# Kernel optimization log

Hardware: AMD Instinct MI355X
Metric: run time of the kernel (lower is better)

Reference implementation:

```python
"""Bidirectional hybrid encoder trunk: DEPTH post-norm (DeepNorm) layers, each with
(1) an adaLN-modulated hybrid token mixer made of parallel head groups, [dilated-mixture
ALiBi attention | bidirectional S5 diagonal state space + GLU], concatenated into one output
projection, and (2) an adaLN-modulated squared-ReLU MLP.

Inputs:  x (BATCH, SEQ, D_MODEL) float32, c (BATCH, D_MODEL) float32 conditioning vector,
         plus per-layer parameters stacked on a leading DEPTH axis.
Output:  (BATCH, SEQ, D_MODEL) float32.
"""
import math
import jax, jax.numpy as jnp
from jax import lax

D_MODEL = 2048
BATCH = 4
SEQ = 8192
DEPTH = 4

ATTN_WIDTH = D_MODEL // 2
HEAD_DIM = 64
N_ATTN_HEADS = ATTN_WIDTH // HEAD_DIM
ATTN_PATTERNS = ((128, 1), (512, 4), (2048, 16))
SSM_WIDTH = D_MODEL - ATTN_WIDTH
SSM_GROUP = 16
SSM_STATE = 64
N_SSM_GROUPS = SSM_WIDTH // SSM_GROUP
IN_WIDTH = 3 * ATTN_WIDTH + SSM_WIDTH
D_FF = 4 * D_MODEL
DEEPNORM_ALPHA = (2 * DEPTH) ** 0.25
DEEPNORM_BETA = (8 * DEPTH) ** -0.25
LN_EPS = 1e-5
NEG_BIG = -1e30
STEP_MIN = 1e-3
STEP_MAX = 1e-1


def _layer_norm(x, g, b):
    xf = x.astype(jnp.float32)
    mu = xf.mean(-1, keepdims=True)
    var = jnp.square(xf - mu).mean(-1, keepdims=True)
    y = (xf - mu) * lax.rsqrt(var + LN_EPS) * g.astype(jnp.float32) + b.astype(jnp.float32)
    return y.astype(x.dtype)


def _rms_norm(x, g):
    xf = x.astype(jnp.float32)
    y = xf * lax.rsqrt(jnp.square(xf).mean(-1, keepdims=True) + LN_EPS) * g.astype(jnp.float32)
    return y.astype(x.dtype)


def _alibi_slopes(n_heads):
    return jnp.exp2(-8.0 * jnp.arange(1, n_heads + 1, dtype=jnp.float32) / n_heads)


def _dilated_band_attention(q, k, v, window, dilation):
    '''One (window, dilation) pattern. q,k,v: (B,H,S,hd). Each query t attends to t + j*dilation,
    |j| <= window/(2*dilation). Keys gathered by stride: the sequence is viewed as dilation residue
    classes of length S/dilation, inside which the pattern is a banded window handled in blocks.
    Returns normalised output (B,H,S,hd) float32 and log softmax denominator (B,H,S).'''
    bsz, nh, seq, hd = q.shape
    half = window // (2 * dilation)
    length = seq // dilation
    nb = -(-length // half)
    lp = nb * half

    def strided(t):
        return t.reshape(bsz, nh, length, dilation, hd).transpose(0, 1, 3, 2, 4)

    qs, ks, vs = strided(q), strided(k), strided(v)
    qb = jnp.pad(qs, ((0, 0), (0, 0), (0, 0), (0, lp - length), (0, 0))).reshape(
        bsz, nh, dilation, nb, half, hd)

    def band(t):
        tp = jnp.pad(t, ((0, 0), (0, 0), (0, 0), (half, lp - length + half), (0, 0))).reshape(
            bsz, nh, dilation, nb + 2, half, hd)
        return jnp.concatenate([tp[:, :, :, 0:nb], tp[:, :, :, 1:nb + 1], tp[:, :, :, 2:nb + 2]], axis=-2)

    kb, vb = band(ks), band(vs)
    q_pos = jnp.arange(nb)[:, None] * half + jnp.arange(half)[None, :]
    k_pos = jnp.arange(nb)[:, None] * half - half + jnp.arange(3 * half)[None, :]
    rel = jnp.abs(k_pos[:, None, :] - q_pos[:, :, None])
    valid = (rel <= half) & (k_pos[:, None, :] >= 0) & (k_pos[:, None, :] < length)
    slopes = _alibi_slopes(nh)
    bias = -slopes[:, None, None, None, None] * (rel * dilation).astype(jnp.float32)

    scores = jnp.einsum('bhrnqd,bhrnkd->bhrnqk', qb, kb).astype(jnp.float32) * (hd ** -0.5) + bias
    scores = jnp.where(valid, scores, NEG_BIG)
    m = scores.max(-1, keepdims=True)
    p = jnp.exp(scores - m)
    den = p.sum(-1)
    out = jnp.einsum('bhrnqk,bhrnkd->bhrnqd', p, vb.astype(jnp.float32)) / den[..., None]
    lse = m[..., 0] + jnp.log(den)
    out = out.reshape(bsz, nh, dilation, lp, hd)[:, :, :, :length].transpose(0, 1, 3, 2, 4)
    lse = lse.reshape(bsz, nh, dilation, lp)[..., :length].transpose(0, 1, 3, 2)
    return out.reshape(bsz, nh, seq, hd), lse.reshape(bsz, nh, seq)


def _dilated_mixture_attention(q, k, v):
    '''LongNet mixture of dilations: per position, pattern outputs weighted by their softmax
    denominators (softmax over the patterns' log-sum-exp). q,k,v: (B,H,S,hd).'''
    outs, lses = [], []
    for window, dilation in ATTN_PATTERNS:
        o, l = _dilated_band_attention(q, k, v, window, dilation)
        outs.append(o)
        lses.append(l)
    w = jax.nn.softmax(jnp.stack(lses), axis=0)
    return jnp.einsum('pbhs,pbhsd->bhsd', w, jnp.stack(outs))


def _complex_affine_combine(e1, e2):
    a1r, a1i, b1r, b1i = e1
    a2r, a2i, b2r, b2i = e2
    return (a1r * a2r - a1i * a2i,
            a1r * a2i + a1i * a2r,
            a2r * b1r - a2i * b1i + b2r,
            a2r * b1i + a2i * b1r + b2i)


def _s5_bidirectional(u, lam_re, lam_im, log_step, b_re, b_im, c_re, c_im, d_skip):
    '''u: (B,S,SSM_WIDTH). Groups of SSM_GROUP channels drive one SSM_STATE complex diagonal state
    (MIMO). Forward and backward scans with separate Lambda/step/B/C, summed, plus D*u.'''
    bsz, seq, _ = u.shape
    f32 = jnp.float32
    ug = u.reshape(bsz, seq, N_SSM_GROUPS, SSM_GROUP).astype(f32)
    y = ug * d_skip.reshape(N_SSM_GROUPS, SSM_GROUP).astype(f32)
    for direction in range(2):
        step = jnp.exp(log_step[direction].astype(f32))[:, None]
        lr, li = lam_re[direction].astype(f32), lam_im[direction].astype(f32)
        mag = jnp.exp(lr * step)
        a_re, a_im = mag * jnp.cos(li * step), mag * jnp.sin(li * step)
        den = lr * lr + li * li
        coef_re = ((a_re - 1.0) * lr + a_im * li) / den
        coef_im = (a_im * lr - (a_re - 1.0) * li) / den
        br, bi = b_re[direction].astype(f32), b_im[direction].astype(f32)
        bb_re = coef_re[..., None] * br - coef_im[..., None] * bi
        bb_im = coef_re[..., None] * bi + coef_im[..., None] * br
        bu_re = jnp.einsum('bsgc,gpc->bsgp', ug, bb_re)
        bu_im = jnp.einsum('bsgc,gpc->bsgp', ug, bb_im)
        shape = bu_re.shape
        elems = (jnp.broadcast_to(a_re, shape), jnp.broadcast_to(a_im, shape), bu_re, bu_im)
        _, _, x_re, x_im = lax.associative_scan(_complex_affine_combine, elems,
                                                reverse=(direction == 1), axis=1)
        y = (y + jnp.einsum('bsgp,gcp->bsgc', x_re, c_re[direction].astype(f32))
             - jnp.einsum('bsgp,gcp->bsgc', x_im, c_im[direction].astype(f32)))
    return y.reshape(bsz, seq, SSM_WIDTH).astype(u.dtype)


def _hybrid_mixer(h, w_in, lam_re, lam_im, log_step, b_re, b_im, c_re, c_im, d_skip,
                  w_glu, b_glu, g_attn, g_ssm, w_out):
    bsz, seq, _ = h.shape
    proj = h @ w_in
    q = proj[..., :ATTN_WIDTH]
    k = proj[..., ATTN_WIDTH:2 * ATTN_WIDTH]
    v = proj[..., 2 * ATTN_WIDTH:3 * ATTN_WIDTH]
    u = proj[..., 3 * ATTN_WIDTH:]

    def heads(t):
        return t.reshape(bsz, seq, N_ATTN_HEADS, HEAD_DIM).transpose(0, 2, 1, 3)

    attn = _dilated_mixture_attention(heads(q), heads(k), heads(v))
    attn = attn.transpose(0, 2, 1, 3).reshape(bsz, seq, ATTN_WIDTH).astype(h.dtype)

    ssm = jax.nn.gelu(_s5_bidirectional(u, lam_re, lam_im, log_step, b_re, b_im, c_re, c_im, d_skip))
    ssm = ssm * jax.nn.sigmoid(ssm @ w_glu + b_glu)

    merged = jnp.concatenate([_rms_norm(attn, g_attn), _rms_norm(ssm, g_ssm)], axis=-1)
    return merged @ w_out


def setup_inputs(seed: int = 0) -> dict:
    key = jax.random.key(seed)
    ks = jax.random.split(key, 24)
    f32 = jnp.float32

    def nrm(k, shape, s):
        return s * jax.random.normal(k, shape, f32)

    lam_shape = (DEPTH, 2, N_SSM_GROUPS, SSM_STATE)
    return {
        'x': nrm(ks[0], (BATCH, SEQ, D_MODEL), 1.0),
        'c': nrm(ks[1], (BATCH, D_MODEL), 1.0),
        'w_ada': nrm(ks[2], (DEPTH, D_MODEL, 6 * D_MODEL), 0.1 * D_MODEL ** -0.5),
        'b_ada': nrm(ks[3], (DEPTH, 6 * D_MODEL), 0.01),
        'w_in': nrm(ks[4], (DEPTH, D_MODEL, IN_WIDTH), D_MODEL ** -0.5),
        'ssm_lam_re': -0.5 * jnp.exp(nrm(ks[5], lam_shape, 0.05)),
        'ssm_lam_im': jnp.pi * jnp.arange(SSM_STATE, dtype=f32) + nrm(ks[6], lam_shape, 0.01),
        'ssm_log_step': jax.random.uniform(ks[7], (DEPTH, 2, N_SSM_GROUPS), f32,
                                           math.log(STEP_MIN), math.log(STEP_MAX)),
        'ssm_b_re': nrm(ks[8], (DEPTH, 2, N_SSM_GROUPS, SSM_STATE, SSM_GROUP), 0.5),
        'ssm_b_im': nrm(ks[9], (DEPTH, 2, N_SSM_GROUPS, SSM_STATE, SSM_GROUP), 0.5),
        'ssm_c_re': nrm(ks[10], (DEPTH, 2, N_SSM_GROUPS, SSM_GROUP, SSM_STATE), (2 * SSM_STATE) ** -0.5),
        'ssm_c_im': nrm(ks[11], (DEPTH, 2, N_SSM_GROUPS, SSM_GROUP, SSM_STATE), (2 * SSM_STATE) ** -0.5),
        'ssm_d': nrm(ks[12], (DEPTH, SSM_WIDTH), 1.0),
        'w_glu': nrm(ks[13], (DEPTH, SSM_WIDTH, SSM_WIDTH), SSM_WIDTH ** -0.5),
        'b_glu': nrm(ks[14], (DEPTH, SSM_WIDTH), 0.01),
        'g_attn': 1.0 + nrm(ks[15], (DEPTH, ATTN_WIDTH), 0.02),
        'g_ssm': 1.0 + nrm(ks[16], (DEPTH, SSM_WIDTH), 0.02),
        'w_out': nrm(ks[17], (DEPTH, D_MODEL, D_MODEL), DEEPNORM_BETA * D_MODEL ** -0.5),
        'ln1_g': 1.0 + nrm(ks[18], (DEPTH, D_MODEL), 0.02),
        'ln1_b': nrm(ks[19], (DEPTH, D_MODEL), 0.02),
        'w_mlp1': nrm(ks[20], (DEPTH, D_MODEL, D_FF), D_MODEL ** -0.5),
        'w_mlp2': nrm(ks[21], (DEPTH, D_FF, D_MODEL), DEEPNORM_BETA * D_FF ** -0.5),
        'ln2_g': 1.0 + nrm(ks[22], (DEPTH, D_MODEL), 0.02),
        'ln2_b': nrm(ks[23], (DEPTH, D_MODEL), 0.02),
    }


def reference(x, c, w_ada, b_ada, w_in, ssm_lam_re, ssm_lam_im, ssm_log_step, ssm_b_re, ssm_b_im,
              ssm_c_re, ssm_c_im, ssm_d, w_glu, b_glu, g_attn, g_ssm, w_out, ln1_g, ln1_b,
              w_mlp1, w_mlp2, ln2_g, ln2_b):
    cond = jax.nn.silu(c)
    for layer in range(DEPTH):
        mods = cond @ w_ada[layer] + b_ada[layer]
        sh1, sc1, g1, sh2, sc2, g2 = jnp.split(mods[:, None, :], 6, axis=-1)
        h = x * (1.0 + sc1) + sh1
        mix = _hybrid_mixer(h, w_in[layer], ssm_lam_re[layer], ssm_lam_im[layer], ssm_log_step[layer],
                            ssm_b_re[layer], ssm_b_im[layer], ssm_c_re[layer], ssm_c_im[layer],
                            ssm_d[layer], w_glu[layer], b_glu[layer], g_attn[layer], g_ssm[layer],
                            w_out[layer])
        x = _layer_norm(DEEPNORM_ALPHA * x + (1.0 + g1) * mix, ln1_g[layer], ln1_b[layer])
        h = x * (1.0 + sc2) + sh2
        ff = jnp.square(jax.nn.relu(h @ w_mlp1[layer])) @ w_mlp2[layer]
        x = _layer_norm(DEEPNORM_ALPHA * x + (1.0 + g2) * ff, ln2_g[layer], ln2_b[layer])
    return x
```

## Files before the change

kernel.hip:

```cpp
#include <hip/hip_runtime.h>
#include <cstdio>
#include <cstdint>
#define GAS __attribute__((address_space(1)))
typedef const __attribute__((address_space(4))) unsigned long long* kargp_t;
__device__ __forceinline__ kargp_t karg() { kargp_t kp = (kargp_t)__builtin_amdgcn_kernarg_segment_ptr(); asm volatile("" : "+s"(kp)); return kp; }
__device__ __forceinline__ const float* IN(int i) { return (const float*)(const GAS float*)karg()[i]; }
__device__ __forceinline__ float* OUTP() { return (float*)(GAS float*)karg()[24]; }
__device__ __forceinline__ unsigned char* WSP() { return (unsigned char*)(GAS unsigned char*)karg()[25]; }
#define WSB(T, off) ((T*)(WSP() + (off)))
namespace pg8 {
#define PG8_LAS __attribute__((address_space(3)))
typedef unsigned short bf16_t;
typedef short bf16x8 __attribute__((ext_vector_type(8)));
typedef float f32x4 __attribute__((ext_vector_type(4)));
typedef unsigned u32x4 __attribute__((ext_vector_type(4)));
constexpr int BM = 256, BK = 64, HALF = 128, HTB = HALF * BK * 2  , STAGE_BYTES = 8 * HTB, NXCD = 8;

__host__ __device__ __forceinline__ int lds_byte(int r, int c) { const int st = (r >> 4) * 2 + (c >> 5), rr = r & 15, cc = c & 31, ob = rr * 64 + cc * 2; return st * 1024 + (ob ^ (((ob >> 9) & 1) << 5)); }
__host__ __device__ __forceinline__ void stage_rc(int b, int& R, int& C) { const int st = b / 1024, sb = b % 1024, swz = sb ^ (((sb >> 9) & 1) << 5); R = (st >> 1) * 16 + swz / 64; C = (st & 1) * 32 + (swz % 64) / 2; }
__host__ __device__ __forceinline__ int perm32(int rho) { const int n = rho >> 4, i = rho & 15; return 8 * (i >> 2) + 4 * n + (i & 3); }

struct Unit { int pm, pn; };
struct Gemm { const bf16_t* A; const bf16_t* Bt; int K; int ars, aks, ldb; };
__host__ __device__ __forceinline__ Gemm gemm_rm(const bf16_t* A, const bf16_t* Bt, int K) { return Gemm{A, Bt, K, K, 16, K}; }

struct StaticOrder {
    int nM, nN, nwg, G, c, WGM;
    __host__ __device__ void init(int M, int N, int G_, int c_, int wgm = 4) { nM = M / BM; nN = N / BM; nwg = nM * nN; G = G_; c = c_; WGM = wgm; }
    __host__ __device__ bool next(int i, Unit& u) const {
        const long L = (long)i * G + c; if (L >= nwg) return false;
        int wgid = (int)L; { const int q = nwg / NXCD, r = nwg % NXCD, xcd = wgid % NXCD, off = wgid / NXCD; wgid = (xcd < r ? xcd * (q + 1) : r * (q + 1) + (xcd - r) * q) + off; }
        const int nig = WGM * nN, gid = wgid / nig, fm = gid * WGM, gsz = (nM - fm) < WGM ? (nM - fm) : WGM;
        u.pm = fm + ((wgid % nig) % gsz); u.pn = (wgid % nig) / gsz; return true;
    }
    __device__ __forceinline__ void a_ready(const Unit&) const {}
    __device__ __forceinline__ void done(const Unit&) const {}
};

__device__ __forceinline__ unsigned cvt_pk_bf16(float lo, float hi) { unsigned r; asm volatile("v_cvt_pk_bf16_f32 %0, %1, %2" : "=v"(r) : "v"(lo), "v"(hi)); return r; }
typedef float f32x2 __attribute__((ext_vector_type(2)));
template <int ACT> struct EpiBf16 {
    static constexpr bool PERM = true, AFTER_DRAIN = false; static constexpr bool MIDK = false;
    bf16_t* O; int ldc; int split_cols; size_t split_stride; float scale0;
    __device__ __forceinline__ void operator()(const f32x4 (&acc)[2][2][4][2], const Unit& u, int wr, int wc, int fr, int fq) const {
        const int row0 = u.pm * BM + wr * 64 + fr; int colt = u.pn * BM; bf16_t* base = O;
        float sc = 1.f; if (split_cols) { const int t = colt / split_cols; base += (size_t)t * split_stride; colt -= t * split_cols; if (t == 0) sc = scale0; }
        const int col0 = colt + wc * 32 + 8 * fq;
#pragma unroll
        for (int ai = 0; ai < 2; ++ai)
#pragma unroll
            for (int m = 0; m < 4; ++m) { bf16_t* rowp = base + (size_t)(row0 + ai * HALF + m * 16) * ldc + col0;
#pragma unroll
                for (int bj = 0; bj < 2; ++bj) { f32x4 v0 = acc[ai][bj][m][0], v1 = acc[ai][bj][m][1];
                    if (ACT == 2) {
#pragma unroll
                        for (int e = 0; e < 4; ++e) { const float a = fmaxf(v0[e], 0.f), b = fmaxf(v1[e], 0.f); v0[e] = a * a; v1[e] = b * b; } }
                    v0 = v0 * sc; v1 = v1 * sc; u32x4 w; w.x = cvt_pk_bf16(v0[0], v0[1]); w.y = cvt_pk_bf16(v0[2], v0[3]); w.z = cvt_pk_bf16(v1[0], v1[1]); w.w = cvt_pk_bf16(v1[2], v1[3]);
                    *(u32x4*)(rowp + bj * HALF) = w; } }
    }
};
__device__ __forceinline__ float bf_lo(unsigned w) { return __uint_as_float(w << 16); }
__device__ __forceinline__ float bf_hi(unsigned w) { return __uint_as_float(w & 0xffff0000u); }
typedef _Float16 f16x8 __attribute__((ext_vector_type(8)));
__device__ __forceinline__ u32x4 pack_f16x8(const f32x4& a, const f32x4& b) { f16x8 h = {(_Float16)a[0], (_Float16)a[1], (_Float16)a[2], (_Float16)a[3], (_Float16)b[0], (_Float16)b[1], (_Float16)b[2], (_Float16)b[3]}; return __builtin_bit_cast(u32x4, h); }
__device__ __forceinline__ void unpack_f16x8(const u32x4& w, f32x4& a, f32x4& b) { const f16x8 h = __builtin_bit_cast(f16x8, w); a = (f32x4){(float)h[0], (float)h[1], (float)h[2], (float)h[3]}; b = (f32x4){(float)h[4], (float)h[5], (float)h[6], (float)h[7]}; }
template <bool MIX> struct EpiResidT {
    static constexpr bool PERM = true, AFTER_DRAIN = false; static constexpr bool MIDK = MIX;
    int l, sub;
    size_t mods_off, stats_off, yb_off, ssq_off; int ldc, gstride, rows_per_batch; float alpha;
    size_t cnt_off;
    PG8_LAS unsigned char* gtab;
    __device__ __forceinline__ void midk(f32x4 (&acc)[2][2][4][2], const Unit& u, int wr, int wc, int fr, int fq) const {
        const f32x2* rf = (const f32x2*)(WSP() + ssq_off); const int row0 = u.pm * BM + wr * 64 + fr;
        float ratio[8];
#pragma unroll
        for (int i = 0; i < 8; ++i) ratio[i] = rf[row0 + (i >> 2) * HALF + (i & 3) * 16].x;
#pragma unroll
        for (int i = 0; i < 8; ++i)
#pragma unroll
            for (int bj = 0; bj < 2; ++bj)
#pragma unroll
                for (int n = 0; n < 2; ++n) acc[i >> 2][bj][i & 3][n] = acc[i >> 2][bj][i & 3][n] * ratio[i];
    }
    __device__ __forceinline__ void gain_table(const Unit& u) const {
        int tid = threadIdx.x; asm volatile("" : "+v"(tid));
        const int w = __builtin_amdgcn_readfirstlane(tid >> 6), lane = tid & 63;
        if (w < 3) {
            const int b = (u.pm * BM) / rows_per_batch; const int ll = sub == 0 ? (l > 0 ? l - 1 : 0) : l;
            const float* src = w == 0 ? (const float*)(WSP() + mods_off) + (size_t)l * 4 * gstride + (sub == 0 ? 2 : 5) * ldc + (size_t)b * gstride
                             : (w == 1 ? IN(sub == 0 ? 22 : 18) + (size_t)ll * ldc : IN(sub == 0 ? 23 : 19) + (size_t)ll * ldc);
            __builtin_amdgcn_global_load_lds((const unsigned*)(src + u.pn * BM + 4 * lane), (PG8_LAS unsigned*)(gtab + w * 1024), 16, 0, 0);
        }
    }
    __device__ __forceinline__ void count_in(const Unit& u) const {
        if (threadIdx.x == 0) __hip_atomic_fetch_add((GAS unsigned*)(WSP() + cnt_off) + (l * 2 + sub) * 128 + u.pm, 1u, __ATOMIC_RELAXED, __HIP_MEMORY_SCOPE_AGENT); }
    __device__ __forceinline__ void operator()(const f32x4 (&acc)[2][2][4][2], const Unit& u, int wr, int wc, int fr, int fq) const {
        const int row0 = u.pm * BM + wr * 64 + fr, col0 = u.pn * BM + wc * 32 + 8 * fq;
        const int b = (u.pm * BM) / rows_per_batch;
        const bool first = (l == 0 && sub == 0);
        bf16_t* YB = (bf16_t*)(WSP() + yb_off);
        const float* gate = (const float*)(WSP() + mods_off) + (size_t)l * 4 * gstride + (sub == 0 ? 2 : 5) * ldc;
        const float* stats = (const float*)(WSP() + stats_off);
        const int ll = sub == 0 ? (l > 0 ? l - 1 : 0) : l;
        const float* lg = IN(sub == 0 ? 22 : 18) + (size_t)ll * ldc; const float* lb = IN(sub == 0 ? 23 : 19) + (size_t)ll * ldc;
        const PG8_LAS float* tb = (const PG8_LAS float*)(gtab) + (wc * 32 + 8 * fq);
        constexpr int NL = MIX ? 8 : 6, NS = 4;
        const f32x2* rfp = (const f32x2*)(WSP() + ssq_off);
        u32x4 wq[2][2][2]; f32x2 stq[2][2]; f32x2 rfq[2][2];
#define EPI_ISSUE(aq_, buf_) do { _Pragma("unroll") for (int mm = 0; mm < 2; ++mm) { const int r_ = row0 + ((aq_) >> 1) * HALF + (((aq_) & 1) * 2 + mm) * 16; \
            const bf16_t* p_ = YB + (size_t)r_ * ldc + col0; const float* sp2_ = stats + 2 * (size_t)r_; \
            asm volatile("global_load_dwordx4 %0, %1, off" : "=&v"(wq[buf_][mm][0]) : "v"(p_) : "memory"); \
            asm volatile("global_load_dwordx4 %0, %1, off offset:256" : "=&v"(wq[buf_][mm][1]) : "v"(p_) : "memory"); \
            asm volatile("global_load_dwordx2 %0, %1, off" : "=&v"(stq[buf_][mm]) : "v"(sp2_) : "memory"); \
            if constexpr (MIX) { const f32x2* rp_ = rfp + r_; asm volatile("global_load_dwordx2 %0, %1, off" : "=&v"(rfq[buf_][mm]) : "v"(rp_) : "memory"); } } } while (0)
#define EPI_WAIT(n_, buf_) do { if constexpr (MIX) asm volatile("s_waitcnt vmcnt(%8)" : "+v"(wq[buf_][0][0]), "+v"(wq[buf_][0][1]), "+v"(wq[buf_][1][0]), "+v"(wq[buf_][1][1]), "+v"(stq[buf_][0]), "+v"(stq[buf_][1]), "+v"(rfq[buf_][0]), "+v"(rfq[buf_][1]) : "n"(n_) : "memory"); \
            else asm volatile("s_waitcnt vmcnt(%6)" : "+v"(wq[buf_][0][0]), "+v"(wq[buf_][0][1]), "+v"(wq[buf_][1][0]), "+v"(wq[buf_][1][1]), "+v"(stq[buf_][0]), "+v"(stq[buf_][1]) : "n"(n_) : "memory"); } while (0)
        EPI_ISSUE(0, 0); EPI_ISSUE(1, 1);
#pragma unroll
        for (int aq = 0; aq < 4; ++aq) { const int ai = aq >> 1, mb_ = (aq & 1) * 2, cb = aq & 1;
            if (aq == 0) { if (cb == 0) EPI_WAIT(NL, 0); } else if (aq == 3) { EPI_WAIT(NS, 1); } else { if (cb == 0) EPI_WAIT(NS + NL, 0); else EPI_WAIT(NS + NL, 1); }
#pragma unroll
            for (int mm = 0; mm < 2; ++mm) { const int m = mb_ + mm; const int r = row0 + ai * HALF + m * 16; const size_t off = (size_t)r * ldc + col0;
                const float mean = first ? 0.f : stq[cb][mm].x, rstd = first ? 1.f : stq[cb][mm].y; float rsm = 1.f; if constexpr (MIX) rsm = rfq[cb][mm].y;
#pragma unroll
                for (int bj = 0; bj < 2; ++bj) { f32x4 xv[2], y[2]; unpack_f16x8(wq[cb][mm][bj], xv[0], xv[1]);
#pragma unroll
                    for (int n = 0; n < 2; ++n) { const f32x4 gv_ = *(const PG8_LAS f32x4*)(tb + bj * HALF + n * 4) + 1.0f;
                        f32x4 gm_ = {alpha, alpha, alpha, alpha}, bt_ = {0.f, 0.f, 0.f, 0.f};
                        if (!first) { gm_ = *(const PG8_LAS f32x4*)(tb + 256 + bj * HALF + n * 4) * alpha; bt_ = *(const PG8_LAS f32x4*)(tb + 512 + bj * HALF + n * 4) * alpha; }
                        y[n] = ((xv[n] - mean) * rstd) * gm_ + bt_ + gv_ * (acc[ai][bj][m][n] * rsm); }
                    { const u32x4 pk_ = pack_f16x8(y[0], y[1]); bf16_t* sp_ = YB + off + bj * HALF;
                      asm volatile("global_store_dwordx4 %0, %1, off sc1\n\ts_nop 1" :: "v"(sp_), "v"(pk_) : "memory"); } } }
            if (aq + 2 < 4) { if (cb == 0) EPI_ISSUE(aq + 2, 0); else EPI_ISSUE(aq + 2, 1); } }
#undef EPI_ISSUE
#undef EPI_WAIT
    }
};

template <class E> struct has_cnt { static constexpr bool v = false; };
template <bool MIX> struct has_cnt<EpiResidT<MIX>> { static constexpr bool v = true; };
template <class E> struct has_gtab { static constexpr bool v = false; };
template <bool MIX> struct has_gtab<EpiResidT<MIX>> { static constexpr bool v = true; };

struct EpiQKVU {
    static constexpr bool PERM = true, AFTER_DRAIN = false; static constexpr bool MIDK = false;
    bf16_t* O; size_t split_stride; float scale0; bf16_t* UX; int nchunk;
    __device__ __forceinline__ void operator()(const f32x4 (&acc)[2][2][4][2], const Unit& u, int wr, int wc, int fr, int fq) const {
        const int row0 = u.pm * BM + wr * 64 + fr; const int t = (u.pn * BM) >> 10; const int colt = (u.pn * BM) & 1023;
        const float sc = (t == 0) ? scale0 : 1.f;
        const int col0 = colt + wc * 32 + 8 * fq;
#pragma unroll
        for (int ai = 0; ai < 2; ++ai)
#pragma unroll
            for (int m = 0; m < 4; ++m) { const int r = row0 + ai * HALF + m * 16;
#pragma unroll
                for (int bj = 0; bj < 2; ++bj) { f32x4 v0 = acc[ai][bj][m][0] * sc, v1 = acc[ai][bj][m][1] * sc;
                    u32x4 w; w.x = cvt_pk_bf16(v0[0], v0[1]); w.y = cvt_pk_bf16(v0[2], v0[3]); w.z = cvt_pk_bf16(v1[0], v1[1]); w.w = cvt_pk_bf16(v1[2], v1[3]);
                    const int col = col0 + bj * HALF;
                    bf16_t* p = (t == 0) ? O + (size_t)r * 1024 + col
                              : (t < 3) ? O + (size_t)t * split_stride + ((size_t)(col >> 6) * (split_stride >> 10) + r) * 64 + (col & 63)
                                        : UX + ((size_t)(col >> 4) * nchunk + (r >> 5)) * 768 + (r & 31) * 16 + (col & 15);
                    *(u32x4*)p = w; } }
    }
};
struct EpiStateF32 {
    static constexpr bool PERM = false, AFTER_DRAIN = false; static constexpr bool MIDK = false;
    float* C;
    __device__ __forceinline__ void operator()(const f32x4 (&acc)[2][2][4][2], const Unit& u, int wr, int wc, int fr, int fq) const {
        const int row0 = u.pm * BM + wr * 64 + fr, col0 = wc * 32 + 4 * fq;
#pragma unroll
        for (int ai = 0; ai < 2; ++ai)
#pragma unroll
            for (int m = 0; m < 4; ++m) { float* rowp = C + (size_t)(row0 + ai * HALF + m * 16) * 256 + col0;
#pragma unroll
                for (int bj = 0; bj < 2; ++bj)
#pragma unroll
                    for (int n = 0; n < 2; ++n) *(f32x4*)(rowp + bj * HALF + n * 16) = acc[ai][bj][m][n]; }
    }
};
__device__ __forceinline__ float gelu_tanh_f(float x) { const float z = 0.7978845608028654f * (x + 0.044715f * x * x * x); return x * __builtin_amdgcn_rcpf(1.f + __expf(-2.f * z)); }
struct EpiSsmY {
    static constexpr bool PERM = true, AFTER_DRAIN = false; static constexpr bool MIDK = false;
    bf16_t* O;
    __device__ __forceinline__ void operator()(const f32x4 (&acc)[2][2][4][2], const Unit& u, int wr, int wc, int fr, int fq) const {
        const int row0 = u.pm * BM + wr * 64 + fr, col0 = (u.pn & 1) * BM + wc * 32 + 8 * fq;
#pragma unroll
        for (int ai = 0; ai < 2; ++ai)
#pragma unroll
            for (int m = 0; m < 4; ++m) { bf16_t* rowp = O + (size_t)(row0 + ai * HALF + m * 16) * 512 + col0;
#pragma unroll
                for (int bj = 0; bj < 2; ++bj) { const f32x4 v0 = acc[ai][bj][m][0], v1 = acc[ai][bj][m][1];
                    u32x4 w; w.x = cvt_pk_bf16(gelu_tanh_f(v0[0]), gelu_tanh_f(v0[1])); w.y = cvt_pk_bf16(gelu_tanh_f(v0[2]), gelu_tanh_f(v0[3]));
                    w.z = cvt_pk_bf16(gelu_tanh_f(v1[0]), gelu_tanh_f(v1[1])); w.w = cvt_pk_bf16(gelu_tanh_f(v1[2]), gelu_tanh_f(v1[3]));
                    *(u32x4*)(rowp + bj * HALF) = w; } }
    }
};
struct EpiGluG {
    static constexpr bool PERM = true, AFTER_DRAIN = false; static constexpr bool MIDK = false;
    const bf16_t* S; size_t gstride; bf16_t* O; int ldo; int ocol; const float* bias; float* ssq;
    __device__ __forceinline__ void operator()(const f32x4 (&acc)[2][2][4][2], const Unit& u, int wr, int wc, int fr, int fq) const {
        const int row0 = u.pm * BM + wr * 64 + fr; const int col0 = u.pn * BM + wc * 32 + 8 * fq;
        f32x4 bv[2][2];
#pragma unroll
        for (int bj = 0; bj < 2; ++bj)
#pragma unroll
            for (int n = 0; n < 2; ++n) bv[bj][n] = *(const f32x4*)(bias + col0 + bj * HALF + 4 * n);
        const bf16_t* __restrict__ Sr = S; bf16_t* __restrict__ Or = O;
#pragma unroll
        for (int ai = 0; ai < 2; ++ai) {
            u32x4 sv[4][2]; float sq[4] = {0.f, 0.f, 0.f, 0.f};
#pragma unroll
            for (int m = 0; m < 4; ++m) { const size_t r = (size_t)(row0 + ai * HALF + m * 16);
#pragma unroll
                for (int bj = 0; bj < 2; ++bj) { const int col = col0 + bj * HALF; sv[m][bj] = *(const u32x4*)(Sr + (size_t)(col >> 4) * gstride + r * 16 + (col & 15)); } }
#pragma unroll
            for (int m = 0; m < 4; ++m) { const size_t r = (size_t)(row0 + ai * HALF + m * 16);
#pragma unroll
                for (int bj = 0; bj < 2; ++bj) { const f32x4 z0 = acc[ai][bj][m][0] + bv[bj][0], z1 = acc[ai][bj][m][1] + bv[bj][1];
                    const int col = col0 + bj * HALF; const u32x4 w_ = sv[m][bj];
                    float s[8] = {bf_lo(w_.x), bf_hi(w_.x), bf_lo(w_.y), bf_hi(w_.y), bf_lo(w_.z), bf_hi(w_.z), bf_lo(w_.w), bf_hi(w_.w)};
                    float o[8];
#pragma unroll
                    for (int e = 0; e < 4; ++e) { o[e] = s[e] * __builtin_amdgcn_rcpf(1.f + __expf(-z0[e])); o[4 + e] = s[4 + e] * __builtin_amdgcn_rcpf(1.f + __expf(-z1[e])); }
                    u32x4 w; w.x = cvt_pk_bf16(o[0], o[1]); w.y = cvt_pk_bf16(o[2], o[3]); w.z = cvt_pk_bf16(o[4], o[5]); w.w = cvt_pk_bf16(o[6], o[7]);
#pragma unroll
                    for (int e2 = 0; e2 < 8; ++e2) sq[m] += o[e2] * o[e2];
                    *(u32x4*)(Or + r * ldo + ocol + col) = w; } }
#pragma unroll
            for (int m = 0; m < 4; ++m) { float q = sq[m]; q += __shfl_xor(q, 16); q += __shfl_xor(q, 32);
                if (fq == 0) ssq[(size_t)(row0 + ai * HALF + m * 16) * 16 + 4 * u.pn + wc] = q; }
            asm volatile("" ::: "memory"); }
    }
};
struct GroupOrder {
    int nMg, nNg, nwg, G, c;
    __host__ __device__ void init(int ngroups, int nMg_, int nNg_, int G_, int c_) { nMg = nMg_; nNg = nNg_; nwg = ngroups * nMg_ * nNg_; G = G_; c = c_; }
    __host__ __device__ bool next(int i, Unit& u) const {
        const long L = (long)i * G + c; if (L >= nwg) return false;
        const int per = nMg * nNg, g = (int)L / per, r = (int)L % per;
        u.pm = g * nMg + r / nNg; u.pn = g * nNg + r % nNg; return true;
    }
    __device__ __forceinline__ void a_ready(const Unit&) const {}
    __device__ __forceinline__ void done(const Unit&) const {}
};

template <class Epi, class Sched, bool ALIGN_EPI = false, bool SP2 = false>
__device__ __forceinline__ void gemm_phase(PG8_LAS unsigned char* lds, const Gemm g, const Sched& S, const Epi& E) {
    int tid_ = threadIdx.x; asm volatile("" : "+v"(tid_));
    const int tid = tid_, wid = __builtin_amdgcn_readfirstlane(tid >> 6), lane = tid & 63, wr = wid >> 2, wc = wid & 3, fr = lane & 15, fq = lane >> 4;
    const int K = g.K, nt = K / BK;
    unsigned voffA[2], voffB[2];
#pragma unroll
    for (int i = 0; i < 2; ++i) { int R, C; stage_rc(tid * 16 + i * 8192, R, C); const int Rb = Epi::PERM ? ((R & ~31) + perm32(R & 31)) : R;
        voffA[i] = (unsigned)(R * g.ars + (C >> 4) * g.aks + (C & 15)) * 2u; voffB[i] = (unsigned)(Rb * g.ldb + C) * 2u; }
    const size_t kstepA = (size_t)g.aks * 8, kstepB = (size_t)(BK * 2);
    const size_t hstepA = (size_t)HALF * g.ars * 2, hstepB = (size_t)HALF * g.ldb * 2;
    const size_t tstepA = 2 * hstepA, tstepB = 2 * hstepB;
    const unsigned ldsw = (unsigned)wid * 1024u;
    const int aoff = lds_byte(wr * 64 + fr, fq * 8), boff = lds_byte(wc * 32 + fr, fq * 8);
#define PG8_SA(b, h) (((b) * 2 + (h)) * HTB)
#define PG8_SB(b, h) ((4 + (b) * 2 + (h)) * HTB)
#define PG8_STAGE(bufoff, gbase, voff) do { _Pragma("unroll") for (int _i = 0; _i < 2; ++_i) \
        __builtin_amdgcn_global_load_lds((const unsigned*)((const char*)(gbase) + (voff)[_i]), (PG8_LAS unsigned*)(lds + (bufoff) + ldsw + _i * 8192), 16, 0, 0); } while (0)
#define PG8_LDA(dst, b, h) do { _Pragma("unroll") for (int m = 0; m < 4; ++m) _Pragma("unroll") for (int k = 0; k < 2; ++k) dst[m][k] = *(const PG8_LAS bf16x8*)(lds + PG8_SA(b, h) + aoff + m * 2048 + k * 1024); } while (0)
#define PG8_LDB(dst, b, h) do { _Pragma("unroll") for (int n = 0; n < 2; ++n) _Pragma("unroll") for (int k = 0; k < 2; ++k) dst[n][k] = *(const PG8_LAS bf16x8*)(lds + PG8_SB(b, h) + boff + n * 2048 + k * 1024); } while (0)
#define PG8_MMA(ai, bj, At, Bt) do { __builtin_amdgcn_s_setprio(1); _Pragma("unroll") for (int m = 0; m < 4; ++m) _Pragma("unroll") for (int n = 0; n < 2; ++n) _Pragma("unroll") for (int k = 0; k < 2; ++k) \
        acc[ai][bj][m][n] = __builtin_amdgcn_mfma_f32_16x16x32_bf16(Bt[n][k], At[m][k], acc[ai][bj][m][n], 0, 0, 0); __builtin_amdgcn_s_setprio(0); } while (0)
#define PG8_WAIT_V(n) asm volatile("s_waitcnt vmcnt(" #n ")" ::: "memory")
#define PG8_WAIT_L(n) asm volatile("s_waitcnt lgkmcnt(" #n ")" ::: "memory")
#define PG8_BAR __builtin_amdgcn_s_barrier()
#define PG8_SCHED __builtin_amdgcn_sched_barrier(0)
    Unit cur, nxt, prv; int ui = 0;
    if (!S.next(0, cur)) return;
    prv = cur;
    bf16x8 At[4][2], B0[2][2], B1[2][2];
    const char* cA = (const char*)g.A + (size_t)cur.pm * tstepA; const char* cB = (const char*)g.Bt + (size_t)cur.pn * tstepB;
    S.a_ready(cur);
    if constexpr (SP2) {
        PG8_STAGE(PG8_SB(0, 0), cB, voffB); PG8_STAGE(PG8_SB(0, 1), cB + hstepB, voffB); PG8_STAGE(PG8_SA(0, 0), cA, voffA); PG8_STAGE(PG8_SA(0, 1), cA + hstepA, voffA);
        if (wr == 1) PG8_BAR;
        PG8_WAIT_V(2); PG8_BAR;
        PG8_STAGE(PG8_SB(1, 0), cB + kstepB, voffB); PG8_STAGE(PG8_SA(1, 0), cA + kstepA, voffA); PG8_STAGE(PG8_SB(1, 1), cB + hstepB + kstepB, voffB);
        PG8_WAIT_V(6); PG8_BAR;
    } else {
        PG8_STAGE(PG8_SB(0, 0), cB, voffB); PG8_STAGE(PG8_SA(0, 0), cA, voffA); PG8_STAGE(PG8_SB(0, 1), cB + hstepB, voffB); PG8_STAGE(PG8_SA(0, 1), cA + hstepA, voffA);
        if (wr == 1) PG8_BAR;
        PG8_WAIT_V(4); PG8_BAR;
        PG8_STAGE(PG8_SB(1, 0), cB + kstepB, voffB); PG8_STAGE(PG8_SA(1, 0), cA + kstepA, voffA); PG8_STAGE(PG8_SB(1, 1), cB + hstepB + kstepB, voffB);
        PG8_WAIT_V(6); PG8_BAR;
    }
    for (;;) {
        const bool has_next = S.next(ui + 1, nxt);
        f32x4 acc[2][2][4][2];
#pragma unroll
        for (int a = 0; a < 2; ++a)
#pragma unroll
            for (int b = 0; b < 2; ++b)
#pragma unroll
                for (int m = 0; m < 4; ++m)
#pragma unroll
                    for (int n = 0; n < 2; ++n) acc[a][b][m][n] = (f32x4){0.f, 0.f, 0.f, 0.f};
        const char* nA = has_next ? (const char*)g.A + (size_t)nxt.pm * tstepA : cA; const char* nB = has_next ? (const char*)g.Bt + (size_t)nxt.pn * tstepB : cB;
#pragma unroll 1
        for (int kh = 0; kh < 2; ++kh) {
        for (int t = kh * (nt >> 1); t < (kh + 1) * (nt >> 1); t += 2) {
            const bool last = (t == nt - 2);
            const char* a1 = cA + (size_t)(t + 1) * kstepA;
            const char* a2 = last ? nA : cA + (size_t)(t + 2) * kstepA; const char* b2 = last ? nB : cB + (size_t)(t + 2) * kstepB;
            const char* a3 = a2 + kstepA; const char* b3 = b2 + kstepB;
            if (last && has_next) S.a_ready(nxt);
            if constexpr (has_gtab<Epi>::v) { if (last) E.gain_table(cur); }
            if constexpr (SP2) {
            PG8_LDB(B0, 0, 0); PG8_LDB(B1, 0, 1); PG8_SCHED; PG8_LDA(At, 0, 0); PG8_STAGE(PG8_SA(1, 1), a1 + hstepA, voffA);
            PG8_WAIT_V(8); PG8_WAIT_L(0); PG8_BAR; PG8_MMA(0, 0, At, B0); PG8_MMA(0, 1, At, B1); PG8_BAR; PG8_SCHED;
            PG8_LDA(At, 0, 1); PG8_STAGE(PG8_SB(0, 0), b2, voffB); PG8_STAGE(PG8_SB(0, 1), b2 + hstepB, voffB); PG8_STAGE(PG8_SA(0, 0), a2, voffA);
            PG8_WAIT_V(8); PG8_WAIT_L(0); PG8_BAR; PG8_MMA(1, 0, At, B0); PG8_MMA(1, 1, At, B1); PG8_BAR; PG8_SCHED;
            PG8_LDB(B0, 1, 0); PG8_LDB(B1, 1, 1); PG8_SCHED; PG8_LDA(At, 1, 0); PG8_STAGE(PG8_SA(0, 1), a2 + hstepA, voffA);
            PG8_WAIT_V(8); PG8_WAIT_L(0); PG8_BAR; PG8_MMA(0, 0, At, B0); PG8_MMA(0, 1, At, B1); PG8_BAR; PG8_SCHED;
            PG8_LDA(At, 1, 1); PG8_STAGE(PG8_SB(1, 0), b3, voffB); PG8_STAGE(PG8_SB(1, 1), b3 + hstepB, voffB); PG8_STAGE(PG8_SA(1, 0), a3, voffA);
            PG8_WAIT_V(8); PG8_WAIT_L(0); PG8_BAR; PG8_MMA(1, 0, At, B0); PG8_MMA(1, 1, At, B1); PG8_BAR; PG8_SCHED;
            } else {
            PG8_LDB(B0, 0, 0); PG8_SCHED; PG8_LDA(At, 0, 0); PG8_STAGE(PG8_SA(1, 1), a1 + hstepA, voffA);
            PG8_WAIT_L(8); PG8_BAR; PG8_WAIT_L(0); PG8_MMA(0, 0, At, B0); PG8_BAR; PG8_SCHED;
            PG8_LDB(B1, 0, 1); PG8_STAGE(PG8_SB(0, 0), b2, voffB);
            PG8_BAR; PG8_WAIT_L(0); PG8_MMA(0, 1, At, B1); PG8_BAR;
            PG8_LDA(At, 0, 1); PG8_STAGE(PG8_SA(0, 0), a2, voffA);
            PG8_BAR; PG8_WAIT_L(0); PG8_MMA(1, 0, At, B0); PG8_BAR; PG8_SCHED;
            PG8_STAGE(PG8_SB(0, 1), b2 + hstepB, voffB);
            PG8_WAIT_V(6); PG8_BAR; PG8_MMA(1, 1, At, B1); PG8_BAR;
            PG8_LDB(B0, 1, 0); PG8_SCHED; PG8_LDA(At, 1, 0); PG8_STAGE(PG8_SA(0, 1), a2 + hstepA, voffA);
            PG8_WAIT_L(8); PG8_BAR; PG8_WAIT_L(0); PG8_MMA(0, 0, At, B0); PG8_BAR; PG8_SCHED;
            PG8_LDB(B1, 1, 1); PG8_STAGE(PG8_SB(1, 0), b3, voffB);
            PG8_BAR; PG8_WAIT_L(0); PG8_MMA(0, 1, At, B1); PG8_BAR;
            PG8_LDA(At, 1, 1); PG8_STAGE(PG8_SA(1, 0), a3, voffA);
            PG8_BAR; PG8_WAIT_L(0); PG8_MMA(1, 0, At, B0); PG8_BAR; PG8_SCHED;
            PG8_STAGE(PG8_SB(1, 1), b3 + hstepB, voffB);
            PG8_WAIT_V(6); PG8_BAR; PG8_MMA(1, 1, At, B1); PG8_BAR;
            }
        }
        if constexpr (Epi::MIDK) { if (kh == 0) E.midk(acc, cur, wr, wc, fr, fq); }
        }
        if constexpr (ALIGN_EPI) { if (wr == 0) PG8_BAR; }
        if constexpr (has_cnt<Epi>::v) { if (ui > 0) E.count_in(prv); prv = cur; }
        if constexpr (!Epi::AFTER_DRAIN) { E(acc, cur, wr, wc, fr, fq); S.done(cur); }
        if (!has_next) break;
        cur = nxt; cA = nA; cB = nB; ++ui;
        if constexpr (ALIGN_EPI) { if (wr == 1) PG8_BAR; }
    }
    PG8_WAIT_V(0);
    if constexpr (!ALIGN_EPI) { if (wr == 0) PG8_BAR; }
    PG8_BAR;
    if constexpr (has_cnt<Epi>::v) E.count_in(cur);
    static_assert(!Epi::AFTER_DRAIN, "after-drain epilogues are not supported by this body");
#undef PG8_SA
#undef PG8_SB
#undef PG8_STAGE
#undef PG8_LDA
#undef PG8_LDB
#undef PG8_MMA
#undef PG8_WAIT_V
#undef PG8_WAIT_L
#undef PG8_BAR
#undef PG8_SCHED
}
}
constexpr int NWAVES = 8;
constexpr int BATCH = 4, SEQ = 8192, DM = 2048, DEPTH = 4;
constexpr int M = BATCH * SEQ;
constexpr int AW = 1024, NH = 16, HD = 64;
constexpr int SW = 1024, SG = 16, SP = 64, NG = 64;
constexpr int INW = 4096, FF = 8192, NMOD = 6 * DM;
constexpr float LN_EPS = 1e-5f;
constexpr float ALPHA = 1.681792830507429f;

constexpr size_t MiB = 1u << 20;
constexpr size_t WS_CTL = 0, CTL_ZERO_BYTES = 1 * MiB;
constexpr size_t WS_RF = 512 * 1024;
constexpr size_t WS_MODS = 1 * MiB;
constexpr size_t WS_STATS = 1 * MiB + 768 * 1024;
constexpr size_t WS_WIN = 2 * MiB;
constexpr size_t WS_WGLU = WS_WIN + 64 * MiB;
constexpr size_t WS_WOUT = WS_WGLU + 8 * MiB;
constexpr size_t WS_W1 = WS_WOUT + 32 * MiB;
constexpr size_t WS_W2 = WS_W1 + 128 * MiB;
constexpr size_t WS_H = WS_W2 + 128 * MiB;
constexpr size_t WS_YB = WS_H + 128 * MiB;
constexpr size_t WS_MRG = WS_YB + 128 * MiB;
constexpr size_t WS_BIG = WS_MRG + 128 * MiB;
constexpr size_t WS_QKV = WS_BIG, WS_UX = WS_BIG + 192 * MiB, WS_S = WS_BIG + 288 * MiB, WS_YACT = WS_BIG + 352 * MiB  , WS_HID = WS_BIG;
constexpr size_t WS_BST = WS_BIG + 512 * MiB;
constexpr size_t WS_WY = WS_BST + 64 * MiB;
constexpr size_t WS_SSQP = WS_WY + 192 * MiB;
constexpr size_t WS_END = WS_SSQP + 4 * MiB;
constexpr size_t WS_LNCNT = 768 * 1024, WS_LNQ = 768 * 1024 + 8192;
constexpr int CW_BAR = 4096;

constexpr int RING_OFF = 0, RING_BYTES = 131072;
constexpr int LDS_BYTES = 163840;
constexpr int LDSCTL_OFF = LDS_BYTES - 1024, MISC_OFF = LDSCTL_OFF + 320;

#define LAS __attribute__((address_space(3)))
typedef unsigned short bf16;
typedef unsigned v4u __attribute__((ext_vector_type(4)));
typedef float f32x4 __attribute__((ext_vector_type(4)));
typedef short bf16x8 __attribute__((ext_vector_type(8)));
typedef GAS unsigned gu32;
typedef GAS unsigned long long gu64;
#define RLX_AGENT __ATOMIC_RELAXED, __HIP_MEMORY_SCOPE_AGENT
#define LDS_WAIT() asm volatile("s_waitcnt lgkmcnt(0)" ::: "memory")
__device__ __forceinline__ unsigned f2bf(float f) { unsigned u = __builtin_bit_cast(unsigned, f); return (u + 0x7fffu + ((u >> 16) & 1u)) >> 16; }
__device__ __forceinline__ unsigned pk2(float lo, float hi) { return f2bf(lo) | (f2bf(hi) << 16); }

#define XB_TMO      128
#define XB_XCNT(j)  (256  + 64 * (j))
#define XB_XSUB(j)  (1280 + 64 * (j))
#define XB_XGEN(j)  (2304 + 64 * (j))
#define XB_TOP      3328
#define XB_TOPGEN   3392
#define XCD_BAR_WORDS 3456
#define XB_SPIN_CAP (1u << 18)

__device__ __forceinline__ unsigned xb_ld(unsigned* p)              { return __hip_atomic_load(p, __ATOMIC_RELAXED, __HIP_MEMORY_SCOPE_AGENT); }
__device__ __forceinline__ unsigned xb_add(unsigned* p, unsigned v) { return __hip_atomic_fetch_add(p, v, __ATOMIC_RELAXED, __HIP_MEMORY_SCOPE_AGENT); }
__device__ __forceinline__ unsigned xb_xcc_id() { return (unsigned)__builtin_amdgcn_s_getreg((3 << 11) | 20) & 0xFu; }
#define XB_SPIN(cond, bar) do { unsigned _sp = 0; while (cond) { __builtin_amdgcn_s_sleep(1); \
    if ((++_sp & 255u) == 0u) { if (xb_ld(&(bar)[XB_TMO])) break; if (_sp > XB_SPIN_CAP) { atomicAdd(&(bar)[XB_TMO], 1u); break; } } } } while (0)

struct XcdBarrier {
    unsigned* bar; unsigned x;
    volatile LAS unsigned* st;
};

__device__ __forceinline__ XcdBarrier xcd_barrier_post(unsigned* bar, volatile LAS unsigned* st) {
    XcdBarrier b; b.bar = bar; b.x = xb_xcc_id(); b.st = st;
    if (threadIdx.x == 0) (void)xb_add(&bar[XB_XCNT(b.x)], 1u);
    return b;
}
__device__ __forceinline__ void xcd_barrier_complete(unsigned* bar, unsigned x, unsigned& nloc, unsigned& nx) {
    const unsigned G = gridDim.x * gridDim.y * gridDim.z;
    unsigned sum, cnt, mine, sp = 0u;
    for (;;) {
        sum = 0u; cnt = 0u; mine = 0u;
#pragma unroll
        for (unsigned j = 0; j < 16; ++j) { const unsigned c = xb_ld(&bar[XB_XCNT(j)]); sum += c; cnt += (c > 0u) ? 1u : 0u; mine = (j == x) ? c : mine; }
        if (sum == G) break;
        __builtin_amdgcn_s_sleep(1);
        if ((++sp & 255u) == 0u) { if (xb_ld(&bar[XB_TMO])) break; if (sp > XB_SPIN_CAP) { atomicAdd(&bar[XB_TMO], 1u); break; } }
    }
    nloc = mine > 0u ? mine : 1u; nx = cnt > 0u ? cnt : 1u;
}

__device__ __forceinline__ void xcd_barrier(const XcdBarrier& b) {
    asm volatile("s_waitcnt vmcnt(0)" ::: "memory");
    __syncthreads();
    if (threadIdx.x == 0) {
        unsigned* bar = b.bar;
        __builtin_amdgcn_s_waitcnt(0);
        unsigned nloc = b.st[0], nx = b.st[1];
        if (nloc == 0u) { xcd_barrier_complete(bar, b.x, nloc, nx); b.st[0] = nloc; b.st[1] = nx; }
        const unsigned old = xb_add(&bar[XB_XSUB(b.x)], 1u);
        const unsigned gen = old / nloc;
        if (old + 1u == (gen + 1u) * nloc) {
            __builtin_amdgcn_fence(__ATOMIC_RELEASE, "agent");
            asm volatile("s_waitcnt vmcnt(0)" ::: "memory");
            const unsigned og = xb_add(&bar[XB_TOP], 1u);
            const unsigned tg = og / nx;
            if (og + 1u == (tg + 1u) * nx) xb_add(&bar[XB_TOPGEN], 1u);
            else XB_SPIN(xb_ld(&bar[XB_TOPGEN]) == tg, bar);
            __builtin_amdgcn_fence(__ATOMIC_ACQUIRE, "agent");
            xb_add(&bar[XB_XGEN(b.x)], 1u);
            asm volatile("s_waitcnt vmcnt(0)" ::: "memory");
        } else {
            XB_SPIN(xb_ld(&bar[XB_XGEN(b.x)]) == gen, bar);
            __builtin_amdgcn_fence(__ATOMIC_ACQUIRE, "agent");
            asm volatile("s_waitcnt vmcnt(0)" ::: "memory");
        }
    }
    __syncthreads();
}
__device__ __forceinline__ int opaque_tid() { int t = threadIdx.x; asm volatile("" : "+v"(t)); return t; }
__device__ __forceinline__ float wave_sum(float v) {
#pragma unroll
    for (int o = 1; o < 64; o <<= 1) v += __shfl_xor(v, o);
    return v;
}
template <int CTRL> __device__ __forceinline__ float dpp_mov_(float v) { return __uint_as_float((unsigned)__builtin_amdgcn_update_dpp(0, (int)__float_as_uint(v), CTRL, 0xF, 0xF, true)); }
__device__ __forceinline__ float wave_sum_fast(float v) {
    v += dpp_mov_<0xB1>(v); v += dpp_mov_<0x4E>(v); v += dpp_mov_<0x141>(v); v += dpp_mov_<0x140>(v);
    { auto r = __builtin_amdgcn_permlane16_swap(__float_as_uint(v), __float_as_uint(v), false, false); v = __uint_as_float(r[0]) + __uint_as_float(r[1]); }
    { auto r = __builtin_amdgcn_permlane32_swap(__float_as_uint(v), __float_as_uint(v), false, false); v = __uint_as_float(r[0]) + __uint_as_float(r[1]); }
    return v;
}
__device__ __forceinline__ void p0_transpose_item(const float* W, int K, int N, bf16* WT, LAS float* scr, int item, int lane, const float* ga = nullptr, const float* gs = nullptr) {
    const int nblk = N / 32, kb = item / nblk, nb = item % nblk, k0 = 64 * kb, n0 = 32 * nb;
    float wv[32];
#pragma unroll
    for (int i = 0; i < 32; ++i) wv[i] = W[(size_t)(k0 + 2 * i + (lane >> 5)) * N + n0 + (lane & 31)];
#pragma unroll
    for (int i = 0; i < 32; ++i) { const int k = k0 + 2 * i + (lane >> 5); const float gk = ga ? (k < 1024 ? ga[k] : gs[k - 1024]) : 1.f; scr[(2 * i + (lane >> 5)) * 33 + (lane & 31)] = wv[i] * gk; }
    LDS_WAIT(); asm volatile("" ::: "memory");
    const int c = lane & 7;
#pragma unroll
    for (int j = 0; j < 4; ++j) { const int n = (lane >> 3) + 8 * j; const LAS float* s = scr + (8 * c) * 33 + n;
        v4u o; o.x = pk2(s[0 * 33], s[1 * 33]); o.y = pk2(s[2 * 33], s[3 * 33]); o.z = pk2(s[4 * 33], s[5 * 33]); o.w = pk2(s[6 * 33], s[7 * 33]);
        *(GAS v4u*)(WT + (size_t)(n0 + n) * K + k0 + 8 * c) = o; }
    LDS_WAIT(); asm volatile("" ::: "memory");
}
struct Ptrs {
    const float* in[24]; float* out; unsigned char* ws;
};

__device__ __forceinline__ void p0_weights(LAS unsigned char* lds, int gw, int ngw, int wave) {
    const int lane = opaque_tid() & 63;
    LAS float* scr = (LAS float*)(lds + RING_OFF + wave * 16384);
    constexpr int I_IN = (DM / 64) * (INW / 32), I_GLU = (SW / 64) * (SW / 32), I_OUT = (DM / 64) * (DM / 32), I_1 = (DM / 64) * (FF / 32), I_2 = (FF / 64) * (DM / 32);
    constexpr int PER_LAYER = I_IN + I_GLU + I_OUT + I_1 + I_2;
    for (int it = gw; it < DEPTH * PER_LAYER; it += ngw) {
        const int l = it / PER_LAYER; int r = it % PER_LAYER;
        if (r < I_IN) { p0_transpose_item(IN(4) + (size_t)l * DM * INW, DM, INW, (bf16*)(WSP() + WS_WIN) + (size_t)l * INW * DM, scr, r, lane); continue; } r -= I_IN;
        if (r < I_GLU) { p0_transpose_item(IN(13) + (size_t)l * SW * SW, SW, SW, (bf16*)(WSP() + WS_WGLU) + (size_t)l * SW * SW, scr, r, lane); continue; } r -= I_GLU;
        if (r < I_OUT) { p0_transpose_item(IN(17) + (size_t)l * DM * DM, DM, DM, (bf16*)(WSP() + WS_WOUT) + (size_t)l * DM * DM, scr, r, lane, IN(15) + (size_t)l * AW, IN(16) + (size_t)l * SW); continue; } r -= I_OUT;
        if (r < I_1) { p0_transpose_item(IN(20) + (size_t)l * DM * FF, DM, FF, (bf16*)(WSP() + WS_W1) + (size_t)l * FF * DM, scr, r, lane); continue; } r -= I_1;
        p0_transpose_item(IN(21) + (size_t)l * FF * DM, FF, DM, (bf16*)(WSP() + WS_W2) + (size_t)l * DM * FF, scr, r, lane);
    }
}
__device__ __forceinline__ void p0_mods(LAS unsigned char* lds, int wave) {
    const int tid = opaque_tid(), lane = tid & 63;
    LAS float* cond = (LAS float*)(lds);
    LAS float* part = (LAS float*)(lds + 32768);
    const float* c = IN(1);
    for (int i = tid; i < BATCH * DM; i += NWAVES * 64) { const float v = c[i]; cond[i] = v / (1.f + __expf(-v)); }
    __syncthreads();
    float* mods = (float*)(WSP() + WS_MODS);
    constexpr int NCH = NMOD / 128;
    for (int it = blockIdx.x; it < DEPTH * NCH; it += gridDim.x) {
        const int l = it / NCH, n0 = (it % NCH) * 128;
        const float* W = IN(2) + (size_t)l * DM * NMOD + n0 + 4 * (lane & 31);
        const int kbase = wave * 256 + (lane >> 5);
        f32x4 a0 = {0.f, 0.f, 0.f, 0.f}, a1 = a0, a2 = a0, a3 = a0;
#pragma unroll 8
        for (int i = 0; i < 128; ++i) { const int k = kbase + 2 * i; const f32x4 w = *(const f32x4*)(W + (size_t)k * NMOD);
            a0 += w * cond[k]; a1 += w * cond[DM + k]; a2 += w * cond[2 * DM + k]; a3 += w * cond[3 * DM + k]; }
        const int slot = wave * 2 + (lane >> 5), cc = 4 * (lane & 31);
        *(LAS f32x4*)(part + (slot * 4 + 0) * 128 + cc) = a0; *(LAS f32x4*)(part + (slot * 4 + 1) * 128 + cc) = a1;
        *(LAS f32x4*)(part + (slot * 4 + 2) * 128 + cc) = a2; *(LAS f32x4*)(part + (slot * 4 + 3) * 128 + cc) = a3;
        __syncthreads();
        { const int b = tid >> 7, col = tid & 127; float s = 0.f;
#pragma unroll
          for (int sl = 0; sl < 16; ++sl) s += part[(sl * 4 + b) * 128 + col];
          mods[((size_t)l * BATCH + b) * NMOD + n0 + col] = s + IN(3)[(size_t)l * NMOD + n0 + col]; }
        __syncthreads();
    }
}
__device__ __forceinline__ void row_mod_pass(const float* X, bf16* H, bf16* YB, const float* mods_l  , int sh_off, int sc_off, int gw, int ngw) {
    const int lane = opaque_tid() & 63;
    for (int r = gw; r < M; r += ngw) {
        const int b = r / SEQ; const float* mb = mods_l + (size_t)b * NMOD;
        const float* xr = X + (size_t)r * DM; bf16* hr = H + (size_t)r * DM; bf16* yr = YB + (size_t)r * DM;
#pragma unroll
        for (int j = 0; j < 8; ++j) { const int col = 4 * (64 * j + lane);
            const f32x4 v = *(const f32x4*)(xr + col), sc = *(const f32x4*)(mb + sc_off + col), sh = *(const f32x4*)(mb + sh_off + col);
            const f32x4 h = v * (sc + 1.0f) + sh;
            uint2 o; o.x = pk2(h[0], h[1]); o.y = pk2(h[2], h[3]); *(uint2*)(hr + col) = o;
            { typedef _Float16 f16x4 __attribute__((ext_vector_type(4))); const f16x4 y = {(_Float16)v[0], (_Float16)v[1], (_Float16)v[2], (_Float16)v[3]}; *(uint2*)(yr + col) = __builtin_bit_cast(uint2, y); } }
    }
}
__device__ __forceinline__ void ln_row_math(int r, int lane, const v4u (&w)[4], bf16* H, float* XO, float* stats, const float* lg, const float* lb, const float* mods_l, int sh_off, int sc_off) {
    float v[4][8]; float s = 0.f;
#pragma unroll
    for (int j = 0; j < 4; ++j) {
        { f32x4 a_, b_; pg8::unpack_f16x8(w[j], a_, b_); v[j][0] = a_[0]; v[j][1] = a_[1]; v[j][2] = a_[2]; v[j][3] = a_[3]; v[j][4] = b_[0]; v[j][5] = b_[1]; v[j][6] = b_[2]; v[j][7] = b_[3]; }
#pragma unroll
        for (int e = 0; e < 8; ++e) s += v[j][e]; }
    const float mean = wave_sum_fast(s) * (1.f / DM); float s2 = 0.f;
#pragma unroll
    for (int j = 0; j < 4; ++j)
#pragma unroll
        for (int e = 0; e < 8; ++e) { v[j][e] -= mean; s2 += v[j][e] * v[j][e]; }
    const float rstd = 1.f / sqrtf(wave_sum_fast(s2) * (1.f / DM) + LN_EPS);
    if (lane == 0) { *(float2*)(stats + 2 * (size_t)r) = make_float2(mean, rstd); }
    const int b = r / SEQ; const float* mb = mods_l ? mods_l + (size_t)b * NMOD : nullptr; bf16* hr = H + (size_t)r * DM;
#pragma unroll
    for (int j = 0; j < 4; ++j) { const int col = 8 * (64 * j + lane);
        f32x4 x[2];
#pragma unroll
        for (int q = 0; q < 2; ++q) { const f32x4 vv = {v[j][4 * q], v[j][4 * q + 1], v[j][4 * q + 2], v[j][4 * q + 3]}; x[q] = vv * rstd * *(const f32x4*)(lg + col + 4 * q) + *(const f32x4*)(lb + col + 4 * q); }
        if (XO) { *(f32x4*)(XO + (size_t)r * DM + col) = x[0]; *(f32x4*)(XO + (size_t)r * DM + col + 4) = x[1]; }
        if (mb) { f32x4 h[2];
#pragma unroll
            for (int q = 0; q < 2; ++q) h[q] = x[q] * (*(const f32x4*)(mb + sc_off + col + 4 * q) + 1.0f) + *(const f32x4*)(mb + sh_off + col + 4 * q);
            v4u o; o.x = pk2(h[0][0], h[0][1]); o.y = pk2(h[0][2], h[0][3]); o.z = pk2(h[1][0], h[1][1]); o.w = pk2(h[1][2], h[1][3]); *(v4u*)(hr + col) = o; } }
}
__device__ __forceinline__ void ln_rows4_sc1(const bf16* YB, bf16* H, float* XO, float* stats, const float* lg, const float* lb, const float* mods_l, int sh_off, int sc_off, int r0) {
    const int lane = opaque_tid() & 63;
    v4u w[4][4];
#pragma unroll
    for (int k = 0; k < 4; ++k)
#pragma unroll
        for (int j = 0; j < 4; ++j) { const bf16* p = YB + (size_t)(r0 + k) * DM + 8 * (64 * j + lane); asm volatile("global_load_dwordx4 %0, %1, off sc1" : "=&v"(w[k][j]) : "v"(p) : "memory"); }
    asm volatile("s_waitcnt vmcnt(0)" : "+v"(w[0][0]), "+v"(w[0][1]), "+v"(w[0][2]), "+v"(w[0][3]), "+v"(w[1][0]), "+v"(w[1][1]), "+v"(w[1][2]), "+v"(w[1][3]),
                                         "+v"(w[2][0]), "+v"(w[2][1]), "+v"(w[2][2]), "+v"(w[2][3]), "+v"(w[3][0]), "+v"(w[3][1]), "+v"(w[3][2]), "+v"(w[3][3]) :: "memory");
#pragma unroll
    for (int k = 0; k < 4; ++k) ln_row_math(r0 + k, lane, w[k], H, XO, stats, lg, lb, mods_l, sh_off, sc_off);
}
__device__ __forceinline__ void ln_queue_pass(LAS unsigned char* lds, int inst, const bf16* YB, bf16* H, float* XO, float* stats, const float* lg, const float* lb, const float* mods_l, int sh_off, int sc_off, int G) {
    typedef GAS unsigned gu32_;
    gu32_* q = (gu32_*)(WSP() + WS_LNQ) + inst * 64; gu32_* cnt = (gu32_*)(WSP() + WS_LNCNT) + inst * 128;
    volatile LAS unsigned* bc = (volatile LAS unsigned*)(lds + LDSCTL_OFF + 1008);
    const int tid = opaque_tid(), wave = tid >> 6;
    for (unsigned it = 0;; ++it) {
        if (tid == 0) { const unsigned hp = __hip_atomic_fetch_add(q, 1u, __ATOMIC_RELAXED, __HIP_MEMORY_SCOPE_AGENT);
            if (hp < 1024u) { const unsigned n = hp >> 3; unsigned panel = n;
                if (G == 256) { const unsigned i = n >> 5, rem = n & 31u; panel = 4u * ((rem >> 2) * 4u + i) + (rem & 3u); }
                for (unsigned spins = 0; __hip_atomic_load(cnt + panel, __ATOMIC_RELAXED, __HIP_MEMORY_SCOPE_AGENT) != 8u && spins < (1u << 24); ++spins) __builtin_amdgcn_s_sleep(4);
                bc[it & 1u] = panel * 256u + (hp & 7u) * 32u; }
            else bc[it & 1u] = 0xFFFFFFFFu; }
        __syncthreads();
        const unsigned rb = bc[it & 1u];
        if (rb == 0xFFFFFFFFu) break;
        ln_rows4_sc1(YB, H, XO, stats, lg, lb, mods_l, sh_off, sc_off, (int)rb + wave * 4);
    }
}
__device__ __forceinline__ void row_factor_pass(const float* SSQP  , float* RF  , int gtid0, int ngt) {
    const int gtid = gtid0 + opaque_tid();
    for (int r = gtid; r < M; r += ngt) {
        float sa = 0.f, ss = 0.f;
#pragma unroll
        for (int j = 0; j < 4; ++j) { const f32x4 a = *(const f32x4*)(SSQP + (size_t)r * 16 + 4 * j), s = *(const f32x4*)(SSQP + ((size_t)M + r) * 16 + 4 * j);
            sa += (a[0] + a[1]) + (a[2] + a[3]); ss += (s[0] + s[1]) + (s[2] + s[3]); }
        const float va = sa * (1.f / AW) + LN_EPS, vs = ss * (1.f / SW) + LN_EPS;
        *(float2*)(RF + 2 * (size_t)r) = make_float2(sqrtf(vs / va), 1.0f / sqrtf(vs));
    }
}
namespace at3 {
typedef short bf16x8 __attribute__((ext_vector_type(8)));
typedef short s16x4 __attribute__((ext_vector_type(4)));
typedef short v4i16_t __attribute__((ext_vector_type(4)));
typedef float f32x4 __attribute__((ext_vector_type(4)));
typedef float f32x2_t __attribute__((ext_vector_type(2))); typedef __bf16 bf16x2_t __attribute__((ext_vector_type(2)));
__device__ __forceinline__ unsigned cvtpk(float lo, float hi) { f32x2_t v = {lo, hi}; bf16x2_t b = __builtin_convertvector(v, bf16x2_t); return __builtin_bit_cast(unsigned, b); }
#define AT_LAS __attribute__((address_space(3)))
#define WG_BAR() asm volatile("s_waitcnt lgkmcnt(0)\n\ts_barrier" ::: "memory")
constexpr int NSTG = 27, NS1 = 5, NS2 = 11, NSLOT2 = 21;
constexpr int KROW = 144, KIMG = 32 * KROW, SUBI = 1056, VIMG = 4 * SUBI, WIMG = KIMG + VIMG;
constexpr int OLW = 68;
constexpr int LDS_OL = 8 * WIMG, LDS_ML = LDS_OL + 256 * OLW * 4, LDS_LL = LDS_ML + 1024, LDS_ATT_END = LDS_LL + 1024;
constexpr float QSCALE = 0.125f * 1.4426950408889634f;
constexpr float THR = 8.f;
__host__ __device__ constexpr int p2_pi(int t) { return t < 9 ? 0 : 1; }
__host__ __device__ constexpr int pi_d(int pi) { return pi == 0 ? 16 : (pi == 1 ? 4 : 1); }
__host__ __device__ constexpr int p2_mt(int t) { return t < 9 ? 16 * t : 16 * (t - 9); }
struct UnitCtx { const char* Kb; const char* Vb; const char* Qb; char* Ob; float* Sq; int T0; };
struct LaneK { unsigned voffR[3]; float jfb0[3]; int lane; };
__device__ __forceinline__ float lane_max16(float x) { auto r = __builtin_amdgcn_permlane16_swap(__float_as_uint(x), __float_as_uint(x), false, false); return fmaxf(__uint_as_float(r[0]), __uint_as_float(r[1])); }
__device__ __forceinline__ float lane_max32(float x) { auto r = __builtin_amdgcn_permlane32_swap(__float_as_uint(x), __float_as_uint(x), false, false); return fmaxf(__uint_as_float(r[0]), __uint_as_float(r[1])); }
template <int S> struct StageInfo {
    static constexpr bool P1 = S < NS1;
    static constexpr int ls = P1 ? S : (S - NS1) % NS2;
    static constexpr int setB = P1 ? 0 : (S - NS1) / NS2;
    static constexpr int slot(int hh) { return 2 * ls + hh; }
};
template <int S> __device__ __forceinline__ void issue_stage(const UnitCtx& c, int wave, const LaneK& L, v4u (&kf)[4], v4u (&vf)[4]) {
    typedef StageInfo<S> SI;
#pragma unroll
    for (int cc = 0; cc < 4; ++cc) {
        long tok; int pi;
        if constexpr (SI::P1) { pi = 2; tok = c.T0 + 32 * wave - 64 + 32 * SI::ls + 8 * cc; }
        else { const int t = (SI::slot(cc >> 1) < NSLOT2) ? SI::slot(cc >> 1) : SI::slot(0); pi = p2_pi(t); const int d = pi_d(pi);
               tok = c.T0 + 2 * wave + SI::setB - 64 * d + d * (p2_mt(t) + 8 * (cc & 1)); }
        const long off = tok * (HD * 2);
        kf[cc] = *(const v4u*)(c.Kb + off + L.voffR[pi]); vf[cc] = *(const v4u*)(c.Vb + off + L.voffR[pi]); }
}
__device__ __forceinline__ void write_images(AT_LAS unsigned char* img, int lane, const v4u (&kf)[4], const v4u (&vf)[4]) {
    AT_LAS unsigned char* kp = img + (lane >> 3) * KROW + (lane & 7) * 16;
    AT_LAS unsigned char* vp = img + KIMG + ((lane & 7) >> 1) * SUBI + (lane >> 3) * 32 + (lane & 1) * 16;
#pragma unroll
    for (int cc = 0; cc < 4; ++cc) { *(AT_LAS v4u*)(kp + cc * 8 * KROW) = kf[cc]; *(AT_LAS v4u*)(vp + cc * 256) = vf[cc]; }
}
__device__ __forceinline__ void read_kfrag(const AT_LAS unsigned char* img, int lane, bf16x8 (&ka)[4]) {
    const AT_LAS unsigned char* p = img + (lane & 15) * KROW + (lane >> 4) * 16;
#pragma unroll
    for (int hh = 0; hh < 2; ++hh) { ka[2 * hh] = *(const AT_LAS bf16x8*)(p + hh * 16 * KROW); ka[2 * hh + 1] = *(const AT_LAS bf16x8*)(p + hh * 16 * KROW + 64); }
}
__device__ __forceinline__ void read_vfrag(const AT_LAS unsigned char* img, int lane, bf16x8 (&va)[4]) {
    const AT_LAS unsigned char* vb = img + KIMG + (4 * (lane >> 4) + ((lane & 15) >> 2)) * 32 + 8 * (lane & 3);
#pragma unroll
    for (int cc = 0; cc < 4; ++cc) {
        const s16x4 lo = __builtin_bit_cast(s16x4, __builtin_amdgcn_ds_read_tr16_b64_v4i16((AT_LAS v4i16_t*)(vb + cc * SUBI)));
        const s16x4 hi = __builtin_bit_cast(s16x4, __builtin_amdgcn_ds_read_tr16_b64_v4i16((AT_LAS v4i16_t*)(vb + cc * SUBI + 512)));
        va[cc] = (bf16x8){lo[0], lo[1], lo[2], lo[3], hi[0], hi[1], hi[2], hi[3]}; }
}
__device__ __forceinline__ bf16x8 softmax_step(const bf16x8 (&ka)[4], const bf16x8 (&qf)[2], const float (&jf0)[2], const float (&jc)[2], const bool (&have)[2], const float (&bsv)[2],
                                               const float (&jlo)[2], const float (&jhi)[2], f32x4 (&oacc)[4], float& m_run, float& l_run) {
    const f32x4 z = {0.f, 0.f, 0.f, 0.f};
    float s[8];
#pragma unroll
    for (int hh = 0; hh < 2; ++hh) {
        if (have[hh]) {
            f32x4 st = __builtin_amdgcn_mfma_f32_16x16x32_bf16(ka[2 * hh], qf[0], z, 0, 0, 0); st = __builtin_amdgcn_mfma_f32_16x16x32_bf16(ka[2 * hh + 1], qf[1], st, 0, 0, 0);
#pragma unroll
            for (int e = 0; e < 4; ++e) { const float jf = jf0[hh] + (jc[hh] + (float)e); const bool valid = (jf >= jlo[hh]) && (jf <= jhi[hh]);
                s[4 * hh + e] = valid ? __builtin_fmaf(-bsv[hh], __builtin_fabsf(jf), st[e]) : -__builtin_inff(); }
        } else {
#pragma unroll
            for (int e = 0; e < 4; ++e) s[4 * hh + e] = -__builtin_inff(); } }
    float mx = fmaxf(fmaxf(fmaxf(s[0], s[1]), fmaxf(s[2], s[3])), fmaxf(fmaxf(s[4], s[5]), fmaxf(s[6], s[7])));
    mx = lane_max16(mx); mx = lane_max32(mx);
    if (__any(mx > m_run + THR)) {
        const float mn = fmaxf(m_run, mx), alpha = __builtin_amdgcn_exp2f(m_run - mn); m_run = mn; l_run *= alpha;
#pragma unroll
        for (int cc = 0; cc < 4; ++cc) oacc[cc] = oacc[cc] * alpha; }
    float p[8]; float ps = 0.f;
#pragma unroll
    for (int k = 0; k < 8; ++k) { p[k] = __builtin_amdgcn_exp2f(s[k] - m_run); ps += p[k]; }
    l_run += ps;
    unsigned pw[4] = {cvtpk(p[0], p[1]), cvtpk(p[2], p[3]), cvtpk(p[4], p[5]), cvtpk(p[6], p[7])};
    return __builtin_bit_cast(bf16x8, *(const v4u*)pw);
}
struct WaveState {
    bf16x8 q1[2][2], q2[2], qn[2];
    f32x4 o1[2][4], o2[4]; float m1[2], l1[2], m2, l2;
    float jlo1[2], jhi1[2], jlo2[2], jhi2[2];
};
__device__ __forceinline__ void load_q(const char* Qb, long tok0, int stride, int lane_, bf16x8 (&qf)[2]) {
    const int lane = opaque_tid() & 63; (void)lane_;
    const char* qp = Qb + ((tok0 + (long)stride * (lane & 15)) * AW + 8 * (lane >> 4)) * 2; qf[0] = *(const bf16x8*)qp; qf[1] = *(const bf16x8*)(qp + 64); }
template <int S> __device__ __forceinline__ void compute_stage(const UnitCtx& c, int wave, const LaneK& L, const float (&bs)[3], AT_LAS unsigned char* lds, AT_LAS unsigned char* img,
                                                               const v4u (&kf)[4], const v4u (&vf)[4], WaveState& W) {
    typedef StageInfo<S> SI;
    const int lane = L.lane, n = lane & 15, g = lane >> 4;
    write_images(img, lane, kf, vf);
    bf16x8 ka[4], va[4];
    read_kfrag(img, lane, ka);
    if constexpr (SI::P1) {
        bf16x8 pb[2];
#pragma unroll
        for (int s2 = 0; s2 < 2; ++s2) {
            const float jf0[2] = {L.jfb0[2], L.jfb0[2]}, jc[2] = {(float)(32 * SI::ls - 16 * s2), (float)(32 * SI::ls + 16 - 16 * s2)}; const bool have[2] = {true, true};
            const float bsv[2] = {bs[2], bs[2]}, jlo[2] = {W.jlo1[s2], W.jlo1[s2]}, jhi[2] = {W.jhi1[s2], W.jhi1[s2]};
            pb[s2] = softmax_step(ka, W.q1[s2], jf0, jc, have, bsv, jlo, jhi, W.o1[s2], W.m1[s2], W.l1[s2]); }
        read_vfrag(img, lane, va);
#pragma unroll
        for (int s2 = 0; s2 < 2; ++s2)
#pragma unroll
            for (int cc = 0; cc < 4; ++cc) W.o1[s2][cc] = __builtin_amdgcn_mfma_f32_16x16x32_bf16(va[cc], pb[s2], W.o1[s2][cc], 0, 0, 0);
    } else {
        constexpr int t0 = SI::slot(0), t1 = SI::slot(1); constexpr bool h1 = t1 < NSLOT2; constexpr int t1c = h1 ? t1 : t0;
        constexpr int p0 = p2_pi(t0), p1 = p2_pi(t1c);
        const float jf0[2] = {L.jfb0[p0], L.jfb0[p1]}, jc[2] = {(float)p2_mt(t0), (float)p2_mt(t1c)}; const bool have[2] = {true, h1};
        const float bsv[2] = {bs[p0], bs[p1]}, jlo[2] = {W.jlo2[p0], W.jlo2[p1]}, jhi[2] = {W.jhi2[p0], W.jhi2[p1]};
        const bf16x8 pb = softmax_step(ka, W.q2, jf0, jc, have, bsv, jlo, jhi, W.o2, W.m2, W.l2);
        read_vfrag(img, lane, va);
#pragma unroll
        for (int cc = 0; cc < 4; ++cc) W.o2[cc] = __builtin_amdgcn_mfma_f32_16x16x32_bf16(va[cc], pb, W.o2[cc], 0, 0, 0);
    }
}
__device__ __forceinline__ void jwin(int tq, int sh, float& lo, float& hi) { const int a = -(tq >> sh), b = (SEQ - 1 - tq) >> sh; lo = (float)(a < -64 ? -64 : a); hi = (float)(b > 64 ? 64 : b); }
__device__ __forceinline__ void begin_pass1(const UnitCtx& c, int wave, const LaneK& L, WaveState& W) {
    const int n = opaque_tid() & 15;
#pragma unroll
    for (int s2 = 0; s2 < 2; ++s2) { W.m1[s2] = -1e30f; W.l1[s2] = 0.f; jwin(c.T0 + 32 * wave + 16 * s2 + n, 0, W.jlo1[s2], W.jhi1[s2]);
#pragma unroll
        for (int cc = 0; cc < 4; ++cc) W.o1[s2][cc] = (f32x4){0.f, 0.f, 0.f, 0.f}; }
}
__device__ __forceinline__ void end_pass1(int wave, const LaneK& L, AT_LAS unsigned char* lds, WaveState& W) {
    const int ln_ = opaque_tid() & 63, n = ln_ & 15, g = ln_ >> 4;
#pragma unroll
    for (int s2 = 0; s2 < 2; ++s2) { const int q = 32 * wave + 16 * s2 + n;
        float lt = W.l1[s2]; lt += __shfl_xor(lt, 16); lt += __shfl_xor(lt, 32);
#pragma unroll
        for (int cc = 0; cc < 4; ++cc) *(AT_LAS f32x4*)(lds + LDS_OL + (q * OLW + 16 * cc + 4 * g) * 4) = W.o1[s2][cc];
        if (g == 0) { *(AT_LAS float*)(lds + LDS_ML + 4 * q) = W.m1[s2]; *(AT_LAS float*)(lds + LDS_LL + 4 * q) = lt; } }
}
__device__ __forceinline__ void begin_pass2(const UnitCtx& c, int r, const LaneK& L, AT_LAS unsigned char* lds, WaveState& W) {
    const int ln_ = opaque_tid() & 63, n = ln_ & 15, g = ln_ >> 4, q = r + 16 * n;
#pragma unroll
    for (int cc = 0; cc < 4; ++cc) W.o2[cc] = *(const AT_LAS f32x4*)(lds + LDS_OL + (q * OLW + 16 * cc + 4 * g) * 4);
    W.m2 = *(const AT_LAS float*)(lds + LDS_ML + 4 * q); const float lq = *(const AT_LAS float*)(lds + LDS_LL + 4 * q); W.l2 = (g == 0) ? lq : 0.f;
    jwin(c.T0 + q, 4, W.jlo2[0], W.jhi2[0]); jwin(c.T0 + q, 2, W.jlo2[1], W.jhi2[1]);
}
__device__ __forceinline__ void end_pass2(const UnitCtx& c, int r, const LaneK& L, WaveState& W) {
    const int ln_ = opaque_tid() & 63, n = ln_ & 15, g = ln_ >> 4;
    float lt = W.l2; lt += __shfl_xor(lt, 16); lt += __shfl_xor(lt, 32);
    const float inv = 1.f / lt;
    char* op = c.Ob + ((long)(c.T0 + r + 16 * n) * DM + 4 * g) * 2;
    float sq = 0.f;
#pragma unroll
    for (int cc = 0; cc < 4; ++cc) { const f32x4 o = W.o2[cc] * inv; sq += (o[0] * o[0] + o[1] * o[1]) + (o[2] * o[2] + o[3] * o[3]);
        uint2 w; w.x = cvtpk(o[0], o[1]); w.y = cvtpk(o[2], o[3]); *(uint2*)(op + 32 * cc) = w; }
    sq += __shfl_xor(sq, 16); sq += __shfl_xor(sq, 32);
    if (g == 0) c.Sq[(size_t)(c.T0 + r + 16 * n) * 16] = sq;
}
template <int S> struct StageLoop {
    static __device__ __forceinline__ void run(const UnitCtx& cur, const UnitCtx& nxt, int wave, const LaneK& L, const float (&bs)[3], AT_LAS unsigned char* lds, AT_LAS unsigned char* img,
                                               v4u (&kf)[3][4], v4u (&vf)[3][4], WaveState& W) {
        constexpr int T = S + 2;
        if constexpr (T < NSTG) issue_stage<T>(cur, wave, L, kf[T % 3], vf[T % 3]);
        else issue_stage<T - NSTG>(nxt, wave, L, kf[T % 3], vf[T % 3]);
        if constexpr (S == NS1 - 3) load_q(cur.Qb, cur.T0 + 2 * wave, 16, L.lane, W.q2);
        if constexpr (S == NS1 + NS2 - 3) load_q(cur.Qb, cur.T0 + 2 * wave + 1, 16, L.lane, W.qn);
        if constexpr (S == NSTG - 3) { load_q(nxt.Qb, nxt.T0 + 32 * wave, 1, L.lane, W.q1[0]); load_q(nxt.Qb, nxt.T0 + 32 * wave + 16, 1, L.lane, W.q1[1]); }
        __builtin_amdgcn_sched_barrier(0);
        if constexpr (S == 0) begin_pass1(cur, wave, L, W);
        if constexpr (S == NS1) { end_pass1(wave, L, lds, W); WG_BAR(); begin_pass2(cur, 2 * wave, L, lds, W); }
        if constexpr (S == NS1 + NS2) { end_pass2(cur, 2 * wave, L, W); W.q2[0] = W.qn[0]; W.q2[1] = W.qn[1]; begin_pass2(cur, 2 * wave + 1, L, lds, W); WG_BAR(); }
        compute_stage<S>(cur, wave, L, bs, lds, img, kf[S % 3], vf[S % 3], W);
        if constexpr (S == NSTG - 1) end_pass2(cur, 2 * wave + 1, L, W);
        __builtin_amdgcn_sched_barrier(0);
        StageLoop<S + 1>::run(cur, nxt, wave, L, bs, lds, img, kf, vf, W);
    }
};
template <> struct StageLoop<NSTG> { static __device__ __forceinline__ void run(const UnitCtx&, const UnitCtx&, int, const LaneK&, const float (&)[3], AT_LAS unsigned char*, AT_LAS unsigned char*, v4u (&)[3][4], v4u (&)[3][4], WaveState&) {} };
__device__ __forceinline__ UnitCtx make_ctx(const bf16* Q, const bf16* K, const bf16* V, bf16* O, float* SSQ, int u) {
    const int sb = u & 31, h = (u >> 5) & 15, b = u >> 9; const size_t rb = (size_t)b * SEQ;
    UnitCtx c; c.Kb = (const char*)(K + ((size_t)h * M + rb) * HD); c.Vb = (const char*)(V + ((size_t)h * M + rb) * HD);
    c.Qb = (const char*)(Q + rb * AW + h * HD); c.Ob = (char*)(O + rb * DM + h * HD); c.Sq = SSQ + rb * 16 + h; c.T0 = sb * 256; return c;
}
__device__ __forceinline__ void attn_phase(const bf16* Q, const bf16* K, const bf16* V, bf16* O  , float* SSQ, AT_LAS unsigned char* lds, int vcu, int G, int wave) {
    LaneK L; L.lane = opaque_tid() & 63;
    const int lane = L.lane, n = lane & 15, g = lane >> 4;
#pragma unroll
    for (int pi = 0; pi < 3; ++pi) { const int d = pi_d(pi); L.voffR[pi] = (unsigned)(d * (lane >> 3) * HD + 8 * (lane & 7)) * 2u; L.jfb0[pi] = (float)(4 * g - 64 - (pi == 2 ? 1 : 16 / d) * n); }
    AT_LAS unsigned char* img = lds + wave * WIMG;
    const int NU = BATCH * NH * (SEQ / 256);
    if (vcu >= NU) return;
    UnitCtx cur = make_ctx(Q, K, V, O, SSQ, vcu);
    v4u kf[3][4], vf[3][4]; WaveState W;
    load_q(cur.Qb, cur.T0 + 32 * wave, 1, lane, W.q1[0]); load_q(cur.Qb, cur.T0 + 32 * wave + 16, 1, lane, W.q1[1]);
    issue_stage<0>(cur, wave, L, kf[0], vf[0]); issue_stage<1>(cur, wave, L, kf[1], vf[1]);
#pragma unroll 1
    for (int k = 0;; ++k) {
        asm volatile("" : "+v"(L.jfb0[0]), "+v"(L.jfb0[1]), "+v"(L.jfb0[2]));
        const int un = vcu + G * (k + 1); const bool has_next = un < NU;
        const UnitCtx nxt = has_next ? make_ctx(Q, K, V, O, SSQ, un) : cur;
        const int h = ((vcu + G * k) >> 5) & 15;
        const float slope2 = exp2f(-0.5f * (float)(h + 1)) * 1.4426950408889634f;
        const float bs[3] = {slope2 * 16.f, slope2 * 4.f, slope2};
        StageLoop<0>::run(cur, nxt, wave, L, bs, lds, img, kf, vf, W);
        if (!has_next) break;
        cur = nxt;
    }
}
}


constexpr int CH = 32, NCHUNK = M / CH  , CPS = SEQ / CH  , KX = 768;
constexpr int T_PW = 0;
constexpr int T_BB = 8192;
constexpr int T_CC = 12288;
constexpr int T_KT = 16384;
typedef float f32x2v __attribute__((ext_vector_type(2)));
__device__ __forceinline__ f32x2v cmul(f32x2v a, f32x2v b) { return (f32x2v){a.x * b.x - a.y * b.y, a.x * b.y + a.y * b.x}; }
__device__ __forceinline__ void ssm_prep_item(int l, int g, LAS unsigned char* lds, bf16* BST  , bf16* WY  ) {
    const int tid = opaque_tid();
    LAS float* T = (LAS float*)lds;
    LAS f32x2v* PW = (LAS f32x2v*)(T + T_PW); LAS f32x2v* BB = (LAS f32x2v*)(T + T_BB); LAS f32x2v* CC = (LAS f32x2v*)(T + T_CC); LAS float* KT = T + T_KT;
    {
#pragma unroll 1
        for (int k = 0; k < 4; ++k) { const int idx = tid + 512 * k; const int dir = idx >> 10, p = (idx >> 4) & 63, c = idx & 15;
            const size_t gi = ((size_t)l * 2 + dir) * NG + g;
            const float step = __expf(IN(7)[gi]); const float lr = IN(5)[gi * SP + p], li = IN(6)[gi * SP + p];
            const float mag = __expf(lr * step); float sn, cs; sincosf(li * step, &sn, &cs);
            const float a_re = mag * cs, a_im = mag * sn, den = lr * lr + li * li;
            const float cf_re = ((a_re - 1.f) * lr + a_im * li) / den, cf_im = (a_im * lr - (a_re - 1.f) * li) / den;
            const float br = IN(8)[(gi * SP + p) * SG + c], bi = IN(9)[(gi * SP + p) * SG + c];
            BB[(dir * 64 + p) * 16 + c] = (f32x2v){cf_re * br - cf_im * bi, cf_re * bi + cf_im * br};
            const int co = (idx >> 6) & 15, pp = idx & 63;
            CC[idx] = (f32x2v){IN(10)[(gi * SG + co) * SP + pp], IN(11)[(gi * SG + co) * SP + pp]}; }
        if (tid < 128) { const int dir = tid >> 6, p = tid & 63; const size_t gi = ((size_t)l * 2 + dir) * NG + g;
            const float step = __expf(IN(7)[gi]); const float lr = IN(5)[gi * SP + p], li = IN(6)[gi * SP + p];
#pragma unroll 1
            for (int e = 1; e <= 32; ++e) { const float mag = __expf(lr * step * (float)e); float sn, cs; sincosf(li * step * (float)e, &sn, &cs);
                PW[(dir * 32 + (e - 1)) * 64 + p] = (f32x2v){mag * cs, mag * sn}; } }
    }
    __syncthreads();
#define PWR_(dir, e, p) ((e) == 0 ? (f32x2v){1.f, 0.f} : PW[((dir) * 32 + ((e) > 0 ? (e) - 1 : 0)) * 64 + (p)])
    {   const int dir = tid >> 8, co = (tid >> 4) & 15, ci = tid & 15;
        float acc[32];
#pragma unroll
        for (int i = 0; i < 32; ++i) acc[i] = 0.f;
#pragma unroll 1
        for (int p = 0; p < 64; ++p) { const f32x2v w = cmul(CC[(dir * 16 + co) * 64 + p], BB[(dir * 64 + p) * 16 + ci]);
            acc[0] += w.x;
#pragma unroll
            for (int lag = 1; lag < 32; ++lag) { const f32x2v pw = PW[(dir * 32 + lag - 1) * 64 + p]; acc[lag] += w.x * pw.x - w.y * pw.y; } }
#pragma unroll
        for (int lag = 0; lag < 32; ++lag) KT[(dir * 32 + lag) * 256 + co * 16 + ci] = acc[lag];
    }
    __syncthreads();
    {   bf16* W = WY + (size_t)g * 512 * KX; const float* Dk = IN(12) + (size_t)l * SW + g * SG;
#pragma unroll 1
        for (int v = tid; v < 512 * 96; v += NWAVES * 64) { const int n = v / 96, kv = v % 96, i = n >> 4, co = n & 15, k0 = 8 * kv;
            float val[8];
            if (k0 < 512) { const int j = k0 >> 4, ci0 = k0 & 15;
                if (j < i) {
#pragma unroll
                    for (int e = 0; e < 8; ++e) val[e] = KT[(0 * 32 + (i - j)) * 256 + co * 16 + ci0 + e];
                } else if (j > i) {
#pragma unroll
                    for (int e = 0; e < 8; ++e) val[e] = KT[(1 * 32 + (j - i)) * 256 + co * 16 + ci0 + e];
                } else { const float dsk = Dk[co];
#pragma unroll
                    for (int e = 0; e < 8; ++e) val[e] = KT[co * 16 + ci0 + e] + KT[32 * 256 + co * 16 + ci0 + e] + ((ci0 + e == co) ? dsk : 0.f); }
            } else { const int q = k0 - 512, dir = q >> 7, comp = (q >> 6) & 1, p0 = q & 63; const int e_ = dir == 0 ? i + 1 : 32 - i;
#pragma unroll
                for (int e = 0; e < 8; ++e) { const f32x2v z = cmul(CC[(dir * 16 + co) * 64 + p0 + e], PW[(dir * 32 + e_ - 1) * 64 + p0 + e]); val[e] = comp == 0 ? z.x : -z.y; } }
            v4u o; o.x = pk2(val[0], val[1]); o.y = pk2(val[2], val[3]); o.z = pk2(val[4], val[5]); o.w = pk2(val[6], val[7]);
            *(v4u*)(W + (size_t)n * KX + k0) = o; }
    }
    {   bf16* B = BST + (size_t)g * 256 * 512;
#pragma unroll 1
        for (int v = tid; v < 256 * 64; v += NWAVES * 64) { const int n = v >> 6, kv = v & 63, dir = n >> 7, comp = (n >> 6) & 1, p = n & 63, j = kv >> 1, ci0 = (kv & 1) * 8;
            const int e_ = dir == 0 ? 31 - j : j; const f32x2v pw = PWR_(dir, e_, p);
            float val[8];
#pragma unroll
            for (int e = 0; e < 8; ++e) { const f32x2v z = cmul(pw, BB[(dir * 64 + p) * 16 + ci0 + e]); val[e] = comp == 0 ? z.x : z.y; }
            v4u o; o.x = pk2(val[0], val[1]); o.y = pk2(val[2], val[3]); o.z = pk2(val[4], val[5]); o.w = pk2(val[6], val[7]);
            *(v4u*)(B + (size_t)n * 512 + 8 * kv) = o; }
    }
#undef PWR_
    __syncthreads();
}
__device__ __forceinline__ void ssm_scan_coop(int l, const float* S  , bf16* UX  , LAS unsigned char* lds, int vcu, int G, int wave) {
    const int lane = opaque_tid() & 63;
    const int seg = wave & 3, slot = wave >> 2;
    LAS float* T = (LAS float*)lds;
    for (int it0 = vcu; it0 < NG * BATCH * 2; it0 += 2 * G) {
        const int it = it0 + slot * G; const bool act = it < NG * BATCH * 2;
        const int itc = act ? it : it0;
        const int dir = itc & 1, b = (itc >> 1) & 3, g = itc >> 3;
        const size_t gi = ((size_t)l * 2 + dir) * NG + g;
        const float step = __expf(IN(7)[gi]); const float lr = IN(5)[gi * SP + lane], li = IN(6)[gi * SP + lane];
        float sn, cs; const float mag = __expf(lr * step * (float)CH); sincosf(li * step * (float)CH, &sn, &cs);
        const float ar = mag * cs, ai = mag * sn;
        const float magS = __expf(lr * step * (float)(CH * 64)); float snS, csS; sincosf(li * step * (float)(CH * 64), &snS, &csS);
        const float Ar = magS * csS, Ai = magS * snS;
        const size_t row0 = (size_t)g * NCHUNK + (size_t)b * CPS;
        const float* Sp = S + row0 * 256 + dir * 128 + lane; bf16* Xp = UX + row0 * KX + 512 + dir * 128 + lane;
        float sr[64], si[64];
#pragma unroll
        for (int k = 0; k < 64; ++k) { const int cc = 64 * seg + k, c = dir ? (CPS - 1 - cc) : cc; sr[k] = Sp[(size_t)c * 256]; si[k] = Sp[(size_t)c * 256 + 64]; }
        float er = 0.f, ei = 0.f;
#pragma unroll
        for (int k = 0; k < 64; ++k) { const float nr = ar * er - ai * ei + sr[k], ni = ar * ei + ai * er + si[k]; er = nr; ei = ni; }
        T[((slot * 4 + seg) * 2 + 0) * 64 + lane] = er; T[((slot * 4 + seg) * 2 + 1) * 64 + lane] = ei;
        __syncthreads();
        er = 0.f; ei = 0.f;
        for (int q = 0; q < seg; ++q) { const float tr = T[((slot * 4 + q) * 2 + 0) * 64 + lane], ti = T[((slot * 4 + q) * 2 + 1) * 64 + lane];
            const float nr = Ar * er - Ai * ei + tr, ni = Ar * ei + Ai * er + ti; er = nr; ei = ni; }
        if (act) {
#pragma unroll
            for (int k = 0; k < 64; ++k) { const int cc = 64 * seg + k, c = dir ? (CPS - 1 - cc) : cc;
                Xp[(size_t)c * KX] = (bf16)f2bf(er); Xp[(size_t)c * KX + 64] = (bf16)f2bf(ei);
                const float nr = ar * er - ai * ei + sr[k], ni = ar * ei + ai * er + si[k]; er = nr; ei = ni; } }
        __syncthreads();
    }
}

__global__ void __launch_bounds__(NWAVES * 64, 2) mega_fwd(Ptrs P_unused) {
    extern __shared__ __attribute__((aligned(16))) unsigned char lds_raw[];
    LAS unsigned char* lds = (LAS unsigned char*)lds_raw;
    const int tid = threadIdx.x, wave = __builtin_amdgcn_readfirstlane(tid >> 6);
    const int G = gridDim.x;
    const int vcu = (G % 8 == 0) ? ((int)blockIdx.x % 8) * (G / 8) + (int)blockIdx.x / 8 : (int)blockIdx.x;
    const int gw = vcu * NWAVES + wave, ngw = G * NWAVES;
    for (int u = tid; u < (LDS_BYTES - LDSCTL_OFF) / 4; u += NWAVES * 64) ((LAS unsigned*)(lds + LDSCTL_OFF))[u] = 0u;
    __syncthreads();
    (void)xcd_barrier_post(WSB(unsigned, WS_CTL) + CW_BAR, (volatile LAS unsigned*)(lds + MISC_OFF) + 8);
#define GRID_BAR() do { XcdBarrier b_; b_.bar = WSB(unsigned, WS_CTL) + CW_BAR; b_.x = xb_xcc_id(); b_.st = (volatile LAS unsigned*)(lds + MISC_OFF) + 8; xcd_barrier(b_); } while (0)

    p0_mods(lds, wave);
    __syncthreads();
    p0_weights(lds, gw, ngw, wave);
    __syncthreads();
    for (int it = vcu; it < DEPTH * NG; it += G) ssm_prep_item(it / NG, it % NG, lds, WSB(bf16, WS_BST) + (size_t)(it / NG) * NG * 256 * 512, WSB(bf16, WS_WY) + (size_t)(it / NG) * NG * 512 * KX);
    GRID_BAR();
    row_mod_pass(IN(0), WSB(bf16, WS_H), WSB(bf16, WS_YB), WSB(float, WS_MODS), 0 * DM, 1 * DM, gw, ngw);
    GRID_BAR();

#pragma unroll 1
    for (int l = 0; l < DEPTH; ++l) {
        { pg8::Gemm g = pg8::gemm_rm(WSB(bf16, WS_H), WSB(bf16, WS_WIN) + (size_t)l * INW * DM, DM); pg8::StaticOrder S; S.init(M, INW, G, (int)blockIdx.x);
          pg8::EpiQKVU E{WSB(bf16, WS_QKV), (size_t)M * AW, at3::QSCALE, WSB(bf16, WS_UX), NCHUNK};
          pg8::gemm_phase<pg8::EpiQKVU, pg8::StaticOrder, true, true>(lds + RING_OFF, g, S, E); }
        GRID_BAR();
        { pg8::Gemm g{WSB(bf16, WS_UX), WSB(bf16, WS_BST) + (size_t)l * NG * 256 * 512, 512, KX, 16, 512}; pg8::GroupOrder S; S.init(NG, 4, 1, G, vcu);
          pg8::EpiStateF32 E{WSB(float, WS_S)};
          pg8::gemm_phase<pg8::EpiStateF32, pg8::GroupOrder, true, true>(lds + RING_OFF, g, S, E); }
        GRID_BAR();
        ssm_scan_coop(l, WSB(float, WS_S), WSB(bf16, WS_UX), lds + RING_OFF, vcu, G, wave);
        __syncthreads();
        at3::attn_phase(WSB(bf16, WS_QKV), WSB(bf16, WS_QKV) + (size_t)M * AW, WSB(bf16, WS_QKV) + (size_t)2 * M * AW, WSB(bf16, WS_MRG), WSB(float, WS_SSQP), lds + RING_OFF, vcu, G, wave);
        GRID_BAR();
        { pg8::Gemm g{WSB(bf16, WS_UX), WSB(bf16, WS_WY) + (size_t)l * NG * 512 * KX, KX, KX, 16, KX}; pg8::GroupOrder S; S.init(NG, 4, 2, G, vcu);
          pg8::EpiSsmY E{WSB(bf16, WS_YACT)};
          pg8::gemm_phase<pg8::EpiSsmY, pg8::GroupOrder, true, true>(lds + RING_OFF, g, S, E); }
        GRID_BAR();
        { pg8::Gemm g{WSB(bf16, WS_YACT), WSB(bf16, WS_WGLU) + (size_t)l * SW * SW, SW, 16, M * 16, SW}; pg8::StaticOrder S; S.init(M, SW, G, (int)blockIdx.x);
          pg8::EpiGluG E{WSB(bf16, WS_YACT), (size_t)M * 16, WSB(bf16, WS_MRG), DM, AW, IN(14) + (size_t)l * SW, WSB(float, WS_SSQP) + (size_t)M * 16};
          pg8::gemm_phase<pg8::EpiGluG, pg8::StaticOrder, true, true>(lds + RING_OFF, g, S, E); }
        GRID_BAR();
        row_factor_pass(WSB(float, WS_SSQP), WSB(float, WS_RF), vcu * NWAVES * 64, G * NWAVES * 64);
        GRID_BAR();
        { pg8::Gemm g = pg8::gemm_rm(WSB(bf16, WS_MRG), WSB(bf16, WS_WOUT) + (size_t)l * DM * DM, DM); pg8::StaticOrder S; S.init(M, DM, G, (int)blockIdx.x);
          pg8::EpiResidT<true> E{l, 0, WS_MODS, WS_STATS, WS_YB, WS_RF, DM, NMOD, SEQ, ALPHA, WS_LNCNT, lds + RING_OFF + pg8::STAGE_BYTES};
          pg8::gemm_phase<pg8::EpiResidT<true>, pg8::StaticOrder, true, true>(lds + RING_OFF, g, S, E); }
        ln_queue_pass(lds, l * 2, WSB(bf16, WS_YB), WSB(bf16, WS_H), nullptr, WSB(float, WS_STATS), IN(18) + (size_t)l * DM, IN(19) + (size_t)l * DM, WSB(float, WS_MODS) + (size_t)l * BATCH * NMOD, 3 * DM, 4 * DM, G);
        GRID_BAR();
        { pg8::Gemm g = pg8::gemm_rm(WSB(bf16, WS_H), WSB(bf16, WS_W1) + (size_t)l * FF * DM, DM); pg8::StaticOrder S; S.init(M, FF, G, (int)blockIdx.x);
          pg8::EpiBf16<2> E{WSB(bf16, WS_HID), FF, 0, 0, 1.f};
          pg8::gemm_phase<pg8::EpiBf16<2>, pg8::StaticOrder, true, true>(lds + RING_OFF, g, S, E); }
        GRID_BAR();
        { pg8::Gemm g = pg8::gemm_rm(WSB(bf16, WS_HID), WSB(bf16, WS_W2) + (size_t)l * DM * FF, FF); pg8::StaticOrder S; S.init(M, DM, G, (int)blockIdx.x);
          pg8::EpiResidT<false> E{l, 1, WS_MODS, WS_STATS, WS_YB, WS_RF, DM, NMOD, SEQ, ALPHA, WS_LNCNT, lds + RING_OFF + pg8::STAGE_BYTES};
          pg8::gemm_phase<pg8::EpiResidT<false>, pg8::StaticOrder, true, true>(lds + RING_OFF, g, S, E); }
        ln_queue_pass(lds, l * 2 + 1, WSB(bf16, WS_YB), WSB(bf16, WS_H), (l + 1 == DEPTH) ? OUTP() : nullptr, WSB(float, WS_STATS), IN(22) + (size_t)l * DM, IN(23) + (size_t)l * DM, (l + 1 < DEPTH) ? WSB(float, WS_MODS) + (size_t)(l + 1) * BATCH * NMOD : nullptr, 0 * DM, 1 * DM, G);
        GRID_BAR();
    }
}

extern "C" void kernel_launch(void* const* d_in, const int* in_sizes, int n_in, void* d_out, int out_size, void* d_ws, size_t ws_size, hipStream_t stream) {
    static int grid = 0;
    if (grid == 0) {
        if (n_in != 24 || out_size != M * DM || ws_size < WS_END) { fprintf(stderr, "kernel_launch: unexpected shapes (n_in %d out %d ws %zu)\n", n_in, out_size, ws_size); grid = -1; return; }
        int dev = 0, cus = 0, per_cu = 0;
        if (hipGetDevice(&dev) != hipSuccess || hipDeviceGetAttribute(&cus, hipDeviceAttributeMultiprocessorCount, dev) != hipSuccess) { grid = -1; return; }
        if (hipFuncSetAttribute((const void*)mega_fwd, hipFuncAttributeMaxDynamicSharedMemorySize, LDS_BYTES) != hipSuccess) { fprintf(stderr, "kernel_launch: hipFuncSetAttribute failed\n"); grid = -1; return; }
        if (hipOccupancyMaxActiveBlocksPerMultiprocessor(&per_cu, (const void*)mega_fwd, NWAVES * 64, LDS_BYTES) != hipSuccess || per_cu < 1)
            fprintf(stderr, "kernel_launch: note: occupancy query reports %d workgroups per CU\n", per_cu);
        (void)hipGetLastError();
        grid = cus;
    }
    if (grid < 0) return;
    if (hipMemsetAsync((char*)d_ws + WS_CTL, 0, CTL_ZERO_BYTES, stream) != hipSuccess) return;
    Ptrs p{};
    for (int i = 0; i < 24; ++i) p.in[i] = (const float*)d_in[i];
    p.out = (float*)d_out; p.ws = (unsigned char*)d_ws;
    hipLaunchKernelGGL(mega_fwd, dim3(grid), dim3(NWAVES * 64), LDS_BYTES, stream, p);
}
```

Before: 12.53 ms.

## Rework MLP1 epilogue store layout, simplify residual epilogue loads, use permlane reductions

For the squared-ReLU MLP1 GEMM, the B-operand row permutation is changed so each lane pair exchanges half its packed output through a DPP swap and writes a full contiguous 16-byte span per row. This is meant to improve store coalescing of the large hidden activation. The residual epilogue drops its LDS gain table and its hand-pipelined inline-asm prefetch in favour of plain register loads. Cross-lane sums now use permlane16/32 swaps instead of shuffles, and the final grid barrier after the last layer is skipped. Together these could lose the latency hiding the explicit prefetch provided and add some DPP overhead.

```diff
diff --git a/kernel.hip b/kernel.hip
--- a/kernel.hip
+++ b/kernel.hip
@@ -8,6 +8,11 @@
 __device__ __forceinline__ float* OUTP() { return (float*)(GAS float*)karg()[24]; }
 __device__ __forceinline__ unsigned char* WSP() { return (unsigned char*)(GAS unsigned char*)karg()[25]; }
 #define WSB(T, off) ((T*)(WSP() + (off)))
+__device__ __forceinline__ float fsum_x16x32(float v) {
+    { auto r = __builtin_amdgcn_permlane16_swap(__float_as_uint(v), __float_as_uint(v), false, false); v = __uint_as_float(r[0]) + __uint_as_float(r[1]); }
+    { auto r = __builtin_amdgcn_permlane32_swap(__float_as_uint(v), __float_as_uint(v), false, false); v = __uint_as_float(r[0]) + __uint_as_float(r[1]); }
+    return v;
+}
 namespace pg8 {
 #define PG8_LAS __attribute__((address_space(3)))
 typedef unsigned short bf16_t;
@@ -39,12 +44,34 @@
 
 __device__ __forceinline__ unsigned cvt_pk_bf16(float lo, float hi) { unsigned r; asm volatile("v_cvt_pk_bf16_f32 %0, %1, %2" : "=v"(r) : "v"(lo), "v"(hi)); return r; }
 typedef float f32x2 __attribute__((ext_vector_type(2)));
+template <class E> struct perm2_of { static constexpr bool v = false; };
+template <int DPPC> __device__ __forceinline__ u32x4 dpp4(const u32x4& x) { u32x4 r; r.x = (unsigned)__builtin_amdgcn_update_dpp(0, (int)x.x, DPPC, 0xF, 0xF, true); r.y = (unsigned)__builtin_amdgcn_update_dpp(0, (int)x.y, DPPC, 0xF, 0xF, true);
+    r.z = (unsigned)__builtin_amdgcn_update_dpp(0, (int)x.z, DPPC, 0xF, 0xF, true); r.w = (unsigned)__builtin_amdgcn_update_dpp(0, (int)x.w, DPPC, 0xF, 0xF, true); return r; }
+__device__ __forceinline__ u32x4 sel4(bool c, const u32x4& a, const u32x4& b) { u32x4 r; r.x = c ? a.x : b.x; r.y = c ? a.y : b.y; r.z = c ? a.z : b.z; r.w = c ? a.w : b.w; return r; }
 template <int ACT> struct EpiBf16 {
     static constexpr bool PERM = true, AFTER_DRAIN = false; static constexpr bool MIDK = false;
     bf16_t* O; int ldc; int split_cols; size_t split_stride; float scale0;
     __device__ __forceinline__ void operator()(const f32x4 (&acc)[2][2][4][2], const Unit& u, int wr, int wc, int fr, int fq) const {
         const int row0 = u.pm * BM + wr * 64 + fr; int colt = u.pn * BM; bf16_t* base = O;
         float sc = 1.f; if (split_cols) { const int t = colt / split_cols; base += (size_t)t * split_stride; colt -= t * split_cols; if (t == 0) sc = scale0; }
+        if constexpr (ACT == 2) {
+            const bool even = (fr & 1) == 0;
+            const int colA = colt + wc * 64 + 8 * fq + (even ? 0 : 32);
+            const long offA = (long)(row0 - (even ? 0 : 1)) * ldc + colA, offB = (long)(row0 + (even ? 1 : 0)) * ldc + colA;
+#pragma unroll
+            for (int ai = 0; ai < 2; ++ai)
+#pragma unroll
+                for (int m = 0; m < 4; ++m) { u32x4 w[2];
+#pragma unroll
+                    for (int bj = 0; bj < 2; ++bj) { f32x4 v0 = acc[ai][bj][m][0], v1 = acc[ai][bj][m][1];
+#pragma unroll
+                        for (int e = 0; e < 4; ++e) { const float a = fmaxf(v0[e], 0.f), b = fmaxf(v1[e], 0.f); v0[e] = a * a; v1[e] = b * b; }
+                        v0 = v0 * sc; v1 = v1 * sc; w[bj].x = cvt_pk_bf16(v0[0], v0[1]); w[bj].y = cvt_pk_bf16(v0[2], v0[3]); w[bj].z = cvt_pk_bf16(v1[0], v1[1]); w[bj].w = cvt_pk_bf16(v1[2], v1[3]); }
+                    const u32x4 recv = dpp4<0xB1>(sel4(even, w[1], w[0]));
+                    const size_t ro = (size_t)(ai * HALF + m * 16) * ldc;
+                    *(u32x4*)(base + offA + ro) = sel4(even, w[0], recv);
+                    *(u32x4*)(base + offB + ro) = sel4(even, recv, w[1]); }
+        } else {
         const int col0 = colt + wc * 32 + 8 * fq;
 #pragma unroll
         for (int ai = 0; ai < 2; ++ai)
@@ -52,13 +79,12 @@
             for (int m = 0; m < 4; ++m) { bf16_t* rowp = base + (size_t)(row0 + ai * HALF + m * 16) * ldc + col0;
 #pragma unroll
                 for (int bj = 0; bj < 2; ++bj) { f32x4 v0 = acc[ai][bj][m][0], v1 = acc[ai][bj][m][1];
-                    if (ACT == 2) {
-#pragma unroll
-                        for (int e = 0; e < 4; ++e) { const float a = fmaxf(v0[e], 0.f), b = fmaxf(v1[e], 0.f); v0[e] = a * a; v1[e] = b * b; } }
                     v0 = v0 * sc; v1 = v1 * sc; u32x4 w; w.x = cvt_pk_bf16(v0[0], v0[1]); w.y = cvt_pk_bf16(v0[2], v0[3]); w.z = cvt_pk_bf16(v1[0], v1[1]); w.w = cvt_pk_bf16(v1[2], v1[3]);
                     *(u32x4*)(rowp + bj * HALF) = w; } }
-    }
-};
+        }
+    }
+};
+template <> struct perm2_of<EpiBf16<2>> { static constexpr bool v = true; };
 __device__ __forceinline__ float bf_lo(unsigned w) { return __uint_as_float(w << 16); }
 __device__ __forceinline__ float bf_hi(unsigned w) { return __uint_as_float(w & 0xffff0000u); }
 typedef _Float16 f16x8 __attribute__((ext_vector_type(8)));
@@ -69,7 +95,6 @@
     int l, sub;
     size_t mods_off, stats_off, yb_off, ssq_off; int ldc, gstride, rows_per_batch; float alpha;
     size_t cnt_off;
-    PG8_LAS unsigned char* gtab;
     __device__ __forceinline__ void midk(f32x4 (&acc)[2][2][4][2], const Unit& u, int wr, int wc, int fr, int fq) const {
         const f32x2* rf = (const f32x2*)(WSP() + ssq_off); const int row0 = u.pm * BM + wr * 64 + fr;
         float ratio[8];
@@ -81,16 +106,6 @@
             for (int bj = 0; bj < 2; ++bj)
 #pragma unroll
                 for (int n = 0; n < 2; ++n) acc[i >> 2][bj][i & 3][n] = acc[i >> 2][bj][i & 3][n] * ratio[i];
-    }
-    __device__ __forceinline__ void gain_table(const Unit& u) const {
-        int tid = threadIdx.x; asm volatile("" : "+v"(tid));
-        const int w = __builtin_amdgcn_readfirstlane(tid >> 6), lane = tid & 63;
-        if (w < 3) {
-            const int b = (u.pm * BM) / rows_per_batch; const int ll = sub == 0 ? (l > 0 ? l - 1 : 0) : l;
-            const float* src = w == 0 ? (const float*)(WSP() + mods_off) + (size_t)l * 4 * gstride + (sub == 0 ? 2 : 5) * ldc + (size_t)b * gstride
-                             : (w == 1 ? IN(sub == 0 ? 22 : 18) + (size_t)ll * ldc : IN(sub == 0 ? 23 : 19) + (size_t)ll * ldc);
-            __builtin_amdgcn_global_load_lds((const unsigned*)(src + u.pn * BM + 4 * lane), (PG8_LAS unsigned*)(gtab + w * 1024), 16, 0, 0);
-        }
     }
     __device__ __forceinline__ void count_in(const Unit& u) const {
         if (threadIdx.x == 0) __hip_atomic_fetch_add((GAS unsigned*)(WSP() + cnt_off) + (l * 2 + sub) * 128 + u.pm, 1u, __ATOMIC_RELAXED, __HIP_MEMORY_SCOPE_AGENT); }
@@ -103,44 +118,42 @@
         const float* stats = (const float*)(WSP() + stats_off);
         const int ll = sub == 0 ? (l > 0 ? l - 1 : 0) : l;
         const float* lg = IN(sub == 0 ? 22 : 18) + (size_t)ll * ldc; const float* lb = IN(sub == 0 ? 23 : 19) + (size_t)ll * ldc;
-        const PG8_LAS float* tb = (const PG8_LAS float*)(gtab) + (wc * 32 + 8 * fq);
-        constexpr int NL = MIX ? 8 : 6, NS = 4;
-        const f32x2* rfp = (const f32x2*)(WSP() + ssq_off);
-        u32x4 wq[2][2][2]; f32x2 stq[2][2]; f32x2 rfq[2][2];
-#define EPI_ISSUE(aq_, buf_) do { _Pragma("unroll") for (int mm = 0; mm < 2; ++mm) { const int r_ = row0 + ((aq_) >> 1) * HALF + (((aq_) & 1) * 2 + mm) * 16; \
-            const bf16_t* p_ = YB + (size_t)r_ * ldc + col0; const float* sp2_ = stats + 2 * (size_t)r_; \
-            asm volatile("global_load_dwordx4 %0, %1, off" : "=&v"(wq[buf_][mm][0]) : "v"(p_) : "memory"); \
-            asm volatile("global_load_dwordx4 %0, %1, off offset:256" : "=&v"(wq[buf_][mm][1]) : "v"(p_) : "memory"); \
-            asm volatile("global_load_dwordx2 %0, %1, off" : "=&v"(stq[buf_][mm]) : "v"(sp2_) : "memory"); \
-            if constexpr (MIX) { const f32x2* rp_ = rfp + r_; asm volatile("global_load_dwordx2 %0, %1, off" : "=&v"(rfq[buf_][mm]) : "v"(rp_) : "memory"); } } } while (0)
-#define EPI_WAIT(n_, buf_) do { if constexpr (MIX) asm volatile("s_waitcnt vmcnt(%8)" : "+v"(wq[buf_][0][0]), "+v"(wq[buf_][0][1]), "+v"(wq[buf_][1][0]), "+v"(wq[buf_][1][1]), "+v"(stq[buf_][0]), "+v"(stq[buf_][1]), "+v"(rfq[buf_][0]), "+v"(rfq[buf_][1]) : "n"(n_) : "memory"); \
-            else asm volatile("s_waitcnt vmcnt(%6)" : "+v"(wq[buf_][0][0]), "+v"(wq[buf_][0][1]), "+v"(wq[buf_][1][0]), "+v"(wq[buf_][1][1]), "+v"(stq[buf_][0]), "+v"(stq[buf_][1]) : "n"(n_) : "memory"); } while (0)
-        EPI_ISSUE(0, 0); EPI_ISSUE(1, 1);
-#pragma unroll
-        for (int aq = 0; aq < 4; ++aq) { const int ai = aq >> 1, mb_ = (aq & 1) * 2, cb = aq & 1;
-            if (aq == 0) { if (cb == 0) EPI_WAIT(NL, 0); } else if (aq == 3) { EPI_WAIT(NS, 1); } else { if (cb == 0) EPI_WAIT(NS + NL, 0); else EPI_WAIT(NS + NL, 1); }
+        f32x4 gv[2][2], gm[2][2], bt[2][2];
+#pragma unroll
+        for (int bj = 0; bj < 2; ++bj)
+#pragma unroll
+            for (int n = 0; n < 2; ++n) { gv[bj][n] = *(const f32x4*)(gate + (size_t)b * gstride + col0 + bj * HALF + n * 4) + 1.0f;
+                if (!first) { gm[bj][n] = *(const f32x4*)(lg + col0 + bj * HALF + n * 4) * alpha; bt[bj][n] = *(const f32x4*)(lb + col0 + bj * HALF + n * 4) * alpha; }
+                else { gm[bj][n] = (f32x4){alpha, alpha, alpha, alpha}; bt[bj][n] = (f32x4){0.f, 0.f, 0.f, 0.f}; } }
+        const bf16_t* __restrict__ Yr = YB; bf16_t* __restrict__ Yw = YB;
+#pragma unroll
+        for (int aq = 0; aq < 4; ++aq) { const int ai = aq >> 1, mb_ = (aq & 1) * 2;
+            f32x4 xv[2][2][2]; float mean[2], rstd[2], rsm[2];
+            { u32x4 w[2][2];
+#pragma unroll
+                for (int mm = 0; mm < 2; ++mm) { const int r = row0 + ai * HALF + (mb_ + mm) * 16; const size_t off = (size_t)r * ldc + col0;
+                    mean[mm] = 0.f; rstd[mm] = 1.f; if (!first) { const f32x2 st = *(const f32x2*)(stats + 2 * (size_t)r); mean[mm] = st.x; rstd[mm] = st.y; }
+                    rsm[mm] = 1.f; if constexpr (MIX) rsm[mm] = ((const f32x2*)(WSP() + ssq_off))[r].y;
+#pragma unroll
+                    for (int bj = 0; bj < 2; ++bj) w[mm][bj] = *(const u32x4*)(Yr + off + bj * HALF); }
+#pragma unroll
+                for (int mm = 0; mm < 2; ++mm)
+#pragma unroll
+                    for (int bj = 0; bj < 2; ++bj) unpack_f16x8(w[mm][bj], xv[mm][bj][0], xv[mm][bj][1]); }
 #pragma unroll
             for (int mm = 0; mm < 2; ++mm) { const int m = mb_ + mm; const int r = row0 + ai * HALF + m * 16; const size_t off = (size_t)r * ldc + col0;
-                const float mean = first ? 0.f : stq[cb][mm].x, rstd = first ? 1.f : stq[cb][mm].y; float rsm = 1.f; if constexpr (MIX) rsm = rfq[cb][mm].y;
-#pragma unroll
-                for (int bj = 0; bj < 2; ++bj) { f32x4 xv[2], y[2]; unpack_f16x8(wq[cb][mm][bj], xv[0], xv[1]);
-#pragma unroll
-                    for (int n = 0; n < 2; ++n) { const f32x4 gv_ = *(const PG8_LAS f32x4*)(tb + bj * HALF + n * 4) + 1.0f;
-                        f32x4 gm_ = {alpha, alpha, alpha, alpha}, bt_ = {0.f, 0.f, 0.f, 0.f};
-                        if (!first) { gm_ = *(const PG8_LAS f32x4*)(tb + 256 + bj * HALF + n * 4) * alpha; bt_ = *(const PG8_LAS f32x4*)(tb + 512 + bj * HALF + n * 4) * alpha; }
-                        y[n] = ((xv[n] - mean) * rstd) * gm_ + bt_ + gv_ * (acc[ai][bj][m][n] * rsm); }
-                    { const u32x4 pk_ = pack_f16x8(y[0], y[1]); bf16_t* sp_ = YB + off + bj * HALF;
+#pragma unroll
+                for (int bj = 0; bj < 2; ++bj) { f32x4 y[2];
+#pragma unroll
+                    for (int n = 0; n < 2; ++n) y[n] = ((xv[mm][bj][n] - mean[mm]) * rstd[mm]) * gm[bj][n] + bt[bj][n] + gv[bj][n] * (acc[ai][bj][m][n] * rsm[mm]);
+                    { const u32x4 pk_ = pack_f16x8(y[0], y[1]); bf16_t* sp_ = Yw + off + bj * HALF;
                       asm volatile("global_store_dwordx4 %0, %1, off sc1\n\ts_nop 1" :: "v"(sp_), "v"(pk_) : "memory"); } } }
-            if (aq + 2 < 4) { if (cb == 0) EPI_ISSUE(aq + 2, 0); else EPI_ISSUE(aq + 2, 1); } }
-#undef EPI_ISSUE
-#undef EPI_WAIT
+            asm volatile("" ::: "memory"); }
     }
 };
 
 template <class E> struct has_cnt { static constexpr bool v = false; };
 template <bool MIX> struct has_cnt<EpiResidT<MIX>> { static constexpr bool v = true; };
-template <class E> struct has_gtab { static constexpr bool v = false; };
-template <bool MIX> struct has_gtab<EpiResidT<MIX>> { static constexpr bool v = true; };
 
 struct EpiQKVU {
     static constexpr bool PERM = true, AFTER_DRAIN = false; static constexpr bool MIDK = false;
@@ -227,7 +240,7 @@
                     for (int e2 = 0; e2 < 8; ++e2) sq[m] += o[e2] * o[e2];
                     *(u32x4*)(Or + r * ldo + ocol + col) = w; } }
 #pragma unroll
-            for (int m = 0; m < 4; ++m) { float q = sq[m]; q += __shfl_xor(q, 16); q += __shfl_xor(q, 32);
+            for (int m = 0; m < 4; ++m) { float q = sq[m]; q = fsum_x16x32(q);
                 if (fq == 0) ssq[(size_t)(row0 + ai * HALF + m * 16) * 16 + 4 * u.pn + wc] = q; }
             asm volatile("" ::: "memory"); }
     }
@@ -251,11 +264,11 @@
     const int K = g.K, nt = K / BK;
     unsigned voffA[2], voffB[2];
 #pragma unroll
-    for (int i = 0; i < 2; ++i) { int R, C; stage_rc(tid * 16 + i * 8192, R, C); const int Rb = Epi::PERM ? ((R & ~31) + perm32(R & 31)) : R;
+    for (int i = 0; i < 2; ++i) { int R, C; stage_rc(tid * 16 + i * 8192, R, C); const int Rb = perm2_of<Epi>::v ? ((R >> 5) * 64 + perm32(R & 31)) : (Epi::PERM ? ((R & ~31) + perm32(R & 31)) : R);
         voffA[i] = (unsigned)(R * g.ars + (C >> 4) * g.aks + (C & 15)) * 2u; voffB[i] = (unsigned)(Rb * g.ldb + C) * 2u; }
     const size_t kstepA = (size_t)g.aks * 8, kstepB = (size_t)(BK * 2);
-    const size_t hstepA = (size_t)HALF * g.ars * 2, hstepB = (size_t)HALF * g.ldb * 2;
-    const size_t tstepA = 2 * hstepA, tstepB = 2 * hstepB;
+    const size_t hstepA = (size_t)HALF * g.ars * 2, hstepB = (size_t)(perm2_of<Epi>::v ? 32 : HALF) * g.ldb * 2;
+    const size_t tstepA = 2 * hstepA, tstepB = (size_t)2 * HALF * g.ldb * 2;
     const unsigned ldsw = (unsigned)wid * 1024u;
     const int aoff = lds_byte(wr * 64 + fr, fq * 8), boff = lds_byte(wc * 32 + fr, fq * 8);
 #define PG8_SA(b, h) (((b) * 2 + (h)) * HTB)
@@ -309,7 +322,6 @@
             const char* a2 = last ? nA : cA + (size_t)(t + 2) * kstepA; const char* b2 = last ? nB : cB + (size_t)(t + 2) * kstepB;
             const char* a3 = a2 + kstepA; const char* b3 = b2 + kstepB;
             if (last && has_next) S.a_ready(nxt);
-            if constexpr (has_gtab<Epi>::v) { if (last) E.gain_table(cur); }
             if constexpr (SP2) {
             PG8_LDB(B0, 0, 0); PG8_LDB(B1, 0, 1); PG8_SCHED; PG8_LDA(At, 0, 0); PG8_STAGE(PG8_SA(1, 1), a1 + hstepA, voffA);
             PG8_WAIT_V(8); PG8_WAIT_L(0); PG8_BAR; PG8_MMA(0, 0, At, B0); PG8_MMA(0, 1, At, B1); PG8_BAR; PG8_SCHED;
@@ -767,7 +779,7 @@
     const int ln_ = opaque_tid() & 63, n = ln_ & 15, g = ln_ >> 4;
 #pragma unroll
     for (int s2 = 0; s2 < 2; ++s2) { const int q = 32 * wave + 16 * s2 + n;
-        float lt = W.l1[s2]; lt += __shfl_xor(lt, 16); lt += __shfl_xor(lt, 32);
+        float lt = W.l1[s2]; lt = fsum_x16x32(lt);
 #pragma unroll
         for (int cc = 0; cc < 4; ++cc) *(AT_LAS f32x4*)(lds + LDS_OL + (q * OLW + 16 * cc + 4 * g) * 4) = W.o1[s2][cc];
         if (g == 0) { *(AT_LAS float*)(lds + LDS_ML + 4 * q) = W.m1[s2]; *(AT_LAS float*)(lds + LDS_LL + 4 * q) = lt; } }
@@ -781,14 +793,14 @@
 }
 __device__ __forceinline__ void end_pass2(const UnitCtx& c, int r, const LaneK& L, WaveState& W) {
     const int ln_ = opaque_tid() & 63, n = ln_ & 15, g = ln_ >> 4;
-    float lt = W.l2; lt += __shfl_xor(lt, 16); lt += __shfl_xor(lt, 32);
+    float lt = W.l2; lt = fsum_x16x32(lt);
     const float inv = 1.f / lt;
     char* op = c.Ob + ((long)(c.T0 + r + 16 * n) * DM + 4 * g) * 2;
     float sq = 0.f;
 #pragma unroll
     for (int cc = 0; cc < 4; ++cc) { const f32x4 o = W.o2[cc] * inv; sq += (o[0] * o[0] + o[1] * o[1]) + (o[2] * o[2] + o[3] * o[3]);
         uint2 w; w.x = cvtpk(o[0], o[1]); w.y = cvtpk(o[2], o[3]); *(uint2*)(op + 32 * cc) = w; }
-    sq += __shfl_xor(sq, 16); sq += __shfl_xor(sq, 32);
+    sq = fsum_x16x32(sq);
     if (g == 0) c.Sq[(size_t)(c.T0 + r + 16 * n) * 16] = sq;
 }
 template <int S> struct StageLoop {
@@ -1003,7 +1015,7 @@
         row_factor_pass(WSB(float, WS_SSQP), WSB(float, WS_RF), vcu * NWAVES * 64, G * NWAVES * 64);
         GRID_BAR();
         { pg8::Gemm g = pg8::gemm_rm(WSB(bf16, WS_MRG), WSB(bf16, WS_WOUT) + (size_t)l * DM * DM, DM); pg8::StaticOrder S; S.init(M, DM, G, (int)blockIdx.x);
-          pg8::EpiResidT<true> E{l, 0, WS_MODS, WS_STATS, WS_YB, WS_RF, DM, NMOD, SEQ, ALPHA, WS_LNCNT, lds + RING_OFF + pg8::STAGE_BYTES};
+          pg8::EpiResidT<true> E{l, 0, WS_MODS, WS_STATS, WS_YB, WS_RF, DM, NMOD, SEQ, ALPHA, WS_LNCNT};
           pg8::gemm_phase<pg8::EpiResidT<true>, pg8::StaticOrder, true, true>(lds + RING_OFF, g, S, E); }
         ln_queue_pass(lds, l * 2, WSB(bf16, WS_YB), WSB(bf16, WS_H), nullptr, WSB(float, WS_STATS), IN(18) + (size_t)l * DM, IN(19) + (size_t)l * DM, WSB(float, WS_MODS) + (size_t)l * BATCH * NMOD, 3 * DM, 4 * DM, G);
         GRID_BAR();
@@ -1012,10 +1024,10 @@
           pg8::gemm_phase<pg8::EpiBf16<2>, pg8::StaticOrder, true, true>(lds + RING_OFF, g, S, E); }
         GRID_BAR();
         { pg8::Gemm g = pg8::gemm_rm(WSB(bf16, WS_HID), WSB(bf16, WS_W2) + (size_t)l * DM * FF, FF); pg8::StaticOrder S; S.init(M, DM, G, (int)blockIdx.x);
-          pg8::EpiResidT<false> E{l, 1, WS_MODS, WS_STATS, WS_YB, WS_RF, DM, NMOD, SEQ, ALPHA, WS_LNCNT, lds + RING_OFF + pg8::STAGE_BYTES};
+          pg8::EpiResidT<false> E{l, 1, WS_MODS, WS_STATS, WS_YB, WS_RF, DM, NMOD, SEQ, ALPHA, WS_LNCNT};
           pg8::gemm_phase<pg8::EpiResidT<false>, pg8::StaticOrder, true, true>(lds + RING_OFF, g, S, E); }
         ln_queue_pass(lds, l * 2 + 1, WSB(bf16, WS_YB), WSB(bf16, WS_H), (l + 1 == DEPTH) ? OUTP() : nullptr, WSB(float, WS_STATS), IN(22) + (size_t)l * DM, IN(23) + (size_t)l * DM, (l + 1 < DEPTH) ? WSB(float, WS_MODS) + (size_t)(l + 1) * BATCH * NMOD : nullptr, 0 * DM, 1 * DM, G);
-        GRID_BAR();
+        if (l + 1 < DEPTH) GRID_BAR();
     }
 }
 
```

Measured after the change: 12.44 ms, median of 3. About the same (-0.8%).
